# Kernel tuning notes

Measured on AMD Instinct MI355X. Metric: run time of the kernel, lower is better.

The kernel has to match this reference:

```python
"""Hybrid bidirectional encoder trunk: 2 layers of parallel head-group token mixing.

Each layer: adaLN-modulated RMSNorm -> ONE combined input projection whose columns are
partitioned among four mixers (Fourier / 2-D neighbourhood attention / bidirectional
retention / Conformer convolution), each with its own SiLU gate path -> concatenation
over head groups -> ONE output projection -> adaLN gate -> residual add. Final RMSNorm.

Inputs:  x (BATCH, SEQ, D_MODEL) float32, c (BATCH, D_MODEL) float32, plus per-layer
         parameters stacked along a leading DEPTH axis.
Output:  (BATCH, SEQ, D_MODEL)
"""
import jax, jax.numpy as jnp
from jax import lax

D_MODEL = 2048
BATCH = 2
SEQ = 4096
DEPTH = 2

GRID_W = 64
D_MIX = D_MODEL
N_MIXERS = 4
D_GROUP = D_MIX // N_MIXERS
HEAD_DIM = 64
N_NA_HEADS = D_GROUP // HEAD_DIM
N_RET_HEADS = D_GROUP // HEAD_DIM
N_FFT_GROUPS = 4
FFT_GROUP_DIM = D_GROUP // N_FFT_GROUPS
NA_KH_MAX = 8
NA_KW = 16
RET_CHUNK = 128
CONV_WIDTH = 31
ROPE_BASE = 10000.0
EPS = 1e-6
N_IN_PIECES = 13
D_IN = N_IN_PIECES * D_GROUP


def _rmsnorm(x, g):
    xf = x.astype(jnp.float32)
    ms = jnp.mean(xf * xf, axis=-1, keepdims=True)
    return (xf * lax.rsqrt(ms + EPS)).astype(x.dtype) * g


def _fourier_mix(u, w_fft):
    """FNet mixing: Re(2-D DFT over (positions, channels of each 128-wide group)), then linear map."""
    B, S, _ = u.shape
    uf = u.astype(jnp.float32).reshape(B, S, N_FFT_GROUPS, FFT_GROUP_DIM)
    y = jnp.real(jnp.fft.fft2(uf, axes=(1, 3), norm="ortho"))
    return y.reshape(B, S, D_GROUP).astype(u.dtype) @ w_fft


def _neighbourhood_attention(q, k, v, rel_bias):
    """2-D neighbourhood attention over the (ROWS, GRID_W) grid.
    q, k, v: (B, S, D_GROUP); rel_bias: (H, 2*NA_KH_MAX-1, 2*NA_KW-1).
    Key/value rows are gathered per query grid row; the column window is a band."""
    B, S, _ = q.shape
    rows = S // GRID_W
    kh = min(NA_KH_MAX, rows)

    def grid(t):
        return t.reshape(B, rows, GRID_W, N_NA_HEADS, HEAD_DIM)

    qg = grid(q) * (HEAD_DIM ** -0.5)
    kg, vg = grid(k), grid(v)
    r = jnp.arange(rows)
    row_start = jnp.clip(r - kh // 2, 0, rows - kh)
    key_rows = row_start[:, None] + jnp.arange(kh)[None, :]
    kb = kg[:, key_rows]
    vb = vg[:, key_rows]
    col = jnp.arange(GRID_W)
    col_start = jnp.clip(col - NA_KW // 2, 0, GRID_W - NA_KW)
    rel_c = col[None, :] - col_start[:, None]
    col_in = (rel_c >= 0) & (rel_c < NA_KW)
    dc = col[None, :] - col[:, None]
    dr = key_rows - r[:, None]
    bias = rel_bias[:, (dr + NA_KH_MAX - 1)[:, :, None, None],
                    jnp.clip(dc + NA_KW - 1, 0, 2 * NA_KW - 2)[None, None]]
    bias = bias.transpose(0, 1, 3, 2, 4)
    s = jnp.einsum('brqhd,brakhd->bhrqak', qg, kb).astype(jnp.float32)
    s = s + bias[None].astype(jnp.float32)
    s = jnp.where(col_in[:, None, :], s, -jnp.inf)
    p = jax.nn.softmax(s.reshape(B, N_NA_HEADS, rows, GRID_W, kh * GRID_W), axis=-1)
    p = p.reshape(B, N_NA_HEADS, rows, GRID_W, kh, GRID_W).astype(v.dtype)
    o = jnp.einsum('bhrqak,brakhd->brqhd', p, vb)
    return o.reshape(B, S, D_GROUP)


def _rotary(t):
    """Rotary relative-position rotation for retention q/k. t: (B, H, S, Dh) float32."""
    S = t.shape[2]
    half = HEAD_DIM // 2
    inv = ROPE_BASE ** (-jnp.arange(half, dtype=jnp.float32) / half)
    ang = jnp.arange(S, dtype=jnp.float32)[:, None] * inv[None, :]
    cos, sin = jnp.cos(ang), jnp.sin(ang)
    t1, t2 = t[..., :half], t[..., half:]
    return jnp.concatenate([t1 * cos - t2 * sin, t1 * sin + t2 * cos], axis=-1)


def _retention_direction(q, k, v, log_gamma, include_diag):
    """Chunkwise-recurrent retention in one direction. q,k,v: (B,H,S,Dh) f32; log_gamma: (H,)."""
    B, H, S, Dh = q.shape
    C = RET_CHUNK
    n = S // C
    qc = q.reshape(B, H, n, C, Dh)
    kc = k.reshape(B, H, n, C, Dh)
    vc = v.reshape(B, H, n, C, Dh)
    idx = jnp.arange(C, dtype=jnp.float32)
    diff = idx[:, None] - idx[None, :]
    mask = (diff >= 0) if include_diag else (diff > 0)
    lg = log_gamma[:, None, None]
    d_intra = jnp.where(mask, jnp.exp(lg * jnp.where(mask, diff, 0.0)), 0.0)
    scores = jnp.einsum('bhnid,bhnjd->bhnij', qc, kc) * d_intra[None, :, None]
    o_intra = jnp.einsum('bhnij,bhnjd->bhnid', scores, vc)
    k_decay = jnp.exp(log_gamma[:, None] * (C - 1 - idx)[None, :])
    kv = jnp.einsum('bhnjd,bhnje->nbhde', kc * k_decay[None, :, None, :, None], vc)
    chunk_decay = jnp.exp(log_gamma * C)[None, :, None, None]

    def step(state, kv_n):
        return chunk_decay * state + kv_n, state

    _, prev = lax.scan(step, jnp.zeros((B, H, Dh, Dh), jnp.float32), kv)
    q_decay = jnp.exp(log_gamma[:, None] * (idx + 1.0)[None, :])
    o_cross = jnp.einsum('bhnid,nbhde->bhnie', qc * q_decay[None, :, None, :, None], prev)
    return (o_intra + o_cross).reshape(B, H, S, Dh)


def _retention(q, k, v, logit_fwd, logit_bwd):
    """Bidirectional multi-scale retention: forward scan (incl. diagonal) + backward scan
    (strictly later positions) with separate decays, then per-head RMSNorm."""
    B, S, _ = q.shape

    def heads(t):
        return t.astype(jnp.float32).reshape(B, S, N_RET_HEADS, HEAD_DIM).transpose(0, 2, 1, 3)

    qh = _rotary(heads(q)) * (HEAD_DIM ** -0.5)
    kh = _rotary(heads(k))
    vh = heads(v)
    lf = jax.nn.log_sigmoid(logit_fwd.astype(jnp.float32))
    lb = jax.nn.log_sigmoid(logit_bwd.astype(jnp.float32))
    fwd = _retention_direction(qh, kh, vh, lf, True)
    bwd = _retention_direction(qh[:, :, ::-1], kh[:, :, ::-1], vh[:, :, ::-1], lb, False)[:, :, ::-1]
    o = fwd + bwd
    o = o * lax.rsqrt(jnp.mean(o * o, axis=-1, keepdims=True) + EPS)
    return o.transpose(0, 2, 1, 3).reshape(B, S, D_GROUP).astype(q.dtype)


def _conformer_conv(a, b, conv_w, conv_b, ln_g, ln_b, w_pw):
    """GLU -> centred depthwise conv (width 31) -> LayerNorm over channels -> swish -> pointwise."""
    u = a * jax.nn.sigmoid(b)
    y = lax.conv_general_dilated(
        u, conv_w[:, None, :].astype(u.dtype), window_strides=(1,),
        padding=[(CONV_WIDTH // 2, CONV_WIDTH // 2)],
        dimension_numbers=('NWC', 'WIO', 'NWC'), feature_group_count=D_GROUP) + conv_b
    yf = y.astype(jnp.float32)
    mu = jnp.mean(yf, axis=-1, keepdims=True)
    var = jnp.mean((yf - mu) ** 2, axis=-1, keepdims=True)
    y = ((yf - mu) * lax.rsqrt(var + EPS)).astype(u.dtype) * ln_g + ln_b
    return jax.nn.silu(y) @ w_pw


def setup_inputs(seed: int = 0) -> dict:
    key = jax.random.key(seed)
    ks = jax.random.split(key, 17)
    f32 = jnp.float32
    nrm = lambda k, shape, s: jax.random.normal(k, shape, f32) * s
    gam = 1.0 - 2.0 ** (-5.0 - jnp.arange(N_RET_HEADS, dtype=f32))
    ret_logit0 = jnp.log(gam) - jnp.log1p(-gam)
    return {
        "x": nrm(ks[0], (BATCH, SEQ, D_MODEL), 1.0),
        "c": nrm(ks[1], (BATCH, D_MODEL), 1.0),
        "norm_g": 1.0 + nrm(ks[2], (DEPTH, D_MODEL), 0.01),
        "w_ada": nrm(ks[3], (DEPTH, D_MODEL, 3 * D_MODEL), 0.5 * D_MODEL ** -0.5),
        "b_ada": nrm(ks[4], (DEPTH, 3 * D_MODEL), 0.01),
        "w_in": nrm(ks[5], (DEPTH, D_MODEL, D_IN), D_MODEL ** -0.5),
        "w_fft": nrm(ks[6], (DEPTH, D_GROUP, D_GROUP), D_GROUP ** -0.5),
        "na_rel_bias": nrm(ks[7], (DEPTH, N_NA_HEADS, 2 * NA_KH_MAX - 1, 2 * NA_KW - 1), 0.02),
        "ret_logit_fwd": ret_logit0[None] + nrm(ks[8], (DEPTH, N_RET_HEADS), 0.01),
        "ret_logit_bwd": ret_logit0[None] + nrm(ks[9], (DEPTH, N_RET_HEADS), 0.01),
        "conv_w": nrm(ks[10], (DEPTH, CONV_WIDTH, D_GROUP), CONV_WIDTH ** -0.5),
        "conv_b": nrm(ks[11], (DEPTH, D_GROUP), 0.01),
        "conv_ln_g": 1.0 + nrm(ks[12], (DEPTH, D_GROUP), 0.01),
        "conv_ln_b": nrm(ks[13], (DEPTH, D_GROUP), 0.01),
        "conv_w_pw": nrm(ks[14], (DEPTH, D_GROUP, D_GROUP), D_GROUP ** -0.5),
        "w_out": nrm(ks[15], (DEPTH, D_MIX, D_MODEL), D_MIX ** -0.5),
        "final_g": 1.0 + nrm(ks[16], (D_MODEL,), 0.01),
    }


def reference(x, c, norm_g, w_ada, b_ada, w_in, w_fft, na_rel_bias, ret_logit_fwd, ret_logit_bwd,
              conv_w, conv_b, conv_ln_g, conv_ln_b, conv_w_pw, w_out, final_g):
    c_act = jax.nn.silu(c)
    for l in range(DEPTH):
        mod = c_act @ w_ada[l] + b_ada[l]
        shift, scale, gate = jnp.split(mod, 3, axis=-1)
        h = _rmsnorm(x, norm_g[l]) * (1.0 + scale[:, None, :]) + shift[:, None, :]
        z = h @ w_in[l]
        (f_x, f_g, na_q, na_k, na_v, na_g, r_q, r_k, r_v, r_g,
         cv_a, cv_b, cv_g) = jnp.split(z, N_IN_PIECES, axis=-1)
        o_fft = _fourier_mix(f_x, w_fft[l]) * jax.nn.silu(f_g)
        o_na = _neighbourhood_attention(na_q, na_k, na_v, na_rel_bias[l]) * jax.nn.silu(na_g)
        o_ret = _retention(r_q, r_k, r_v, ret_logit_fwd[l], ret_logit_bwd[l]) * jax.nn.silu(r_g)
        o_cv = _conformer_conv(cv_a, cv_b, conv_w[l], conv_b[l], conv_ln_g[l], conv_ln_b[l],
                               conv_w_pw[l]) * jax.nn.silu(cv_g)
        y = jnp.concatenate([o_fft, o_na, o_ret, o_cv], axis=-1) @ w_out[l]
        x = x + gate[:, None, :] * y
    return _rmsnorm(x, final_g)
```

## Files before the change

kernel.hip:

```cpp
#include <hip/hip_runtime.h>
#include <hip/hip_cooperative_groups.h>
#include <cstdio>
#include <cstdint>
namespace cg = cooperative_groups;

#ifndef ONE_LAUNCH
#define ONE_LAUNCH 1
#endif

__device__ __forceinline__ int obid() { int b = (int)blockIdx.x; asm volatile("" : "+s"(b)); return b; }
__device__ __forceinline__ int otid() { int t; asm volatile("v_mov_b32 %0, %1" : "=v"(t) : "v"(threadIdx.x)); return t; }
namespace pg8 {
#define PG8_LAS __attribute__((address_space(3)))
typedef unsigned short bf16_t;
typedef short bf16x8 __attribute__((ext_vector_type(8)));
typedef float f32x4 __attribute__((ext_vector_type(4)));
typedef unsigned u32x4 __attribute__((ext_vector_type(4)));
constexpr int BM = 256, BK = 64, HALF = 128, HTB = HALF * BK * 2, STAGE_BYTES = 8 * HTB, NXCD = 8, WGM = 8;

__host__ __device__ __forceinline__ int lds_byte(int r, int c) { const int st = (r >> 4) * 2 + (c >> 5), rr = r & 15, cc = c & 31, ob = rr * 64 + cc * 2; return st * 1024 + (ob ^ (((ob >> 9) & 1) << 5)); }
__host__ __device__ __forceinline__ void stage_rc(int b, int& R, int& C) { const int st = b / 1024, sb = b % 1024, swz = sb ^ (((sb >> 9) & 1) << 5); R = (st >> 1) * 16 + swz / 64; C = (st & 1) * 32 + (swz % 64) / 2; }
__host__ __device__ __forceinline__ int perm32(int rho) { const int n = rho >> 4, i = rho & 15; return 8 * (i >> 2) + 4 * n + (i & 3); }

struct Unit { int pm, pn, aux, pad; const char* A; const char* B; };
struct Gemm { int lda, ldb, K; };

struct StaticOrder {
    int nM, nN, nwg, G, c;
    __host__ __device__ void init(int M, int N, int G_, int c_) { nM = M / BM; nN = N / BM; nwg = nM * nN; G = G_; c = c_; }
    __device__ bool next(int i, Unit& u) const {
        const long L = (long)i * G + c; if (L >= nwg) return false;
        int wgid = __builtin_amdgcn_readfirstlane((int)L); { const int q = nwg / NXCD, r = nwg % NXCD, xcd = wgid % NXCD, off = wgid / NXCD; wgid = (xcd < r ? xcd * (q + 1) : r * (q + 1) + (xcd - r) * q) + off; }
        const int nig = WGM * nN, gid = wgid / nig, fm = gid * WGM, gsz = (nM - fm) < WGM ? (nM - fm) : WGM;
        u.pm = __builtin_amdgcn_readfirstlane(fm + ((wgid % nig) % gsz)); u.pn = __builtin_amdgcn_readfirstlane((wgid % nig) / gsz); return true;
    }
};

__device__ __forceinline__ unsigned cvt_pk_bf16(float lo, float hi) { unsigned r; asm volatile("v_cvt_pk_bf16_f32 %0, %1, %2" : "=v"(r) : "v"(lo), "v"(hi)); return r; }

template <class Epi, class Sched, bool ALIGN_EPI>
__device__ __forceinline__ void gemm_phase(PG8_LAS unsigned char* lds, const Gemm g, const Sched& S, const Epi& E) {
    const int tid = otid(), wid = __builtin_amdgcn_readfirstlane(tid >> 6), lane = tid & 63, wr = wid >> 2, wc = wid & 3, fr = lane & 15, fq = lane >> 4;
    const int K = g.K, nt = K / BK;
    unsigned voffA[2], voffB[2];
#pragma unroll
    for (int i = 0; i < 2; ++i) { int R, C; stage_rc(tid * 16 + i * 8192, R, C); const int Rb = Epi::PERM ? ((R & ~31) + perm32(R & 31)) : R;
        voffA[i] = (unsigned)(R * g.lda + C) * 2u; voffB[i] = (unsigned)(Rb * g.ldb + C) * 2u; }
    const size_t kstep = (size_t)(BK * 2);
    const size_t hA = (size_t)HALF * g.lda * 2, hB = (size_t)HALF * g.ldb * 2;
    const unsigned ldsw = (unsigned)wid * 1024u;
    const int aoff = lds_byte(wr * 64 + fr, fq * 8), boff = lds_byte(wc * 32 + fr, fq * 8);
#define PG8_SA(b, h) (((b) * 2 + (h)) * HTB)
#define PG8_SB(b, h) ((4 + (b) * 2 + (h)) * HTB)
#define PG8_STAGE(bufoff, gbase, voff) do { _Pragma("unroll") for (int _i = 0; _i < 2; ++_i) \
        __builtin_amdgcn_global_load_lds((const unsigned*)((const char*)(gbase) + (voff)[_i]), (PG8_LAS unsigned*)(lds + (bufoff) + ldsw + _i * 8192), 16, 0, 0); } while (0)
#define PG8_LDA(dst, b, h) do { _Pragma("unroll") for (int m = 0; m < 4; ++m) _Pragma("unroll") for (int k = 0; k < 2; ++k) dst[m][k] = *(const PG8_LAS bf16x8*)(lds + PG8_SA(b, h) + aoff + m * 2048 + k * 1024); } while (0)
#define PG8_LDB(dst, b, h) do { _Pragma("unroll") for (int n = 0; n < 2; ++n) _Pragma("unroll") for (int k = 0; k < 2; ++k) dst[n][k] = *(const PG8_LAS bf16x8*)(lds + PG8_SB(b, h) + boff + n * 2048 + k * 1024); } while (0)
#define PG8_MMA(ai, bj, At, Bt) do { __builtin_amdgcn_s_setprio(1); _Pragma("unroll") for (int m = 0; m < 4; ++m) _Pragma("unroll") for (int n = 0; n < 2; ++n) _Pragma("unroll") for (int k = 0; k < 2; ++k) \
        acc[ai][bj][m][n] = __builtin_amdgcn_mfma_f32_16x16x32_bf16(Bt[n][k], At[m][k], acc[ai][bj][m][n], 0, 0, 0); __builtin_amdgcn_s_setprio(0); } while (0)
#define PG8_WAIT_V(n) asm volatile("s_waitcnt vmcnt(" #n ")" ::: "memory")
#define PG8_WAIT_L(n) asm volatile("s_waitcnt lgkmcnt(" #n ")" ::: "memory")
#define PG8_BAR __builtin_amdgcn_s_barrier()
#define PG8_SCHED __builtin_amdgcn_sched_barrier(0)
    Unit cur, nxt; int ui = 0;
    if (!S.next(0, cur)) return;
    f32x4 acc[2][2][4][2];
#pragma unroll
    for (int a = 0; a < 2; ++a)
#pragma unroll
        for (int b = 0; b < 2; ++b)
#pragma unroll
            for (int m = 0; m < 4; ++m)
#pragma unroll
                for (int n = 0; n < 2; ++n) acc[a][b][m][n] = (f32x4){0.f, 0.f, 0.f, 0.f};
    bf16x8 At[4][2], B0[2][2], B1[2][2];
    const char* cA = cur.A; const char* cB = cur.B;
    PG8_STAGE(PG8_SB(0, 0), cB, voffB); PG8_STAGE(PG8_SB(0, 1), cB + hB, voffB); PG8_STAGE(PG8_SA(0, 0), cA, voffA); PG8_STAGE(PG8_SA(0, 1), cA + hA, voffA);
    if (wr == 1) PG8_BAR;
    PG8_WAIT_V(2); PG8_BAR;
    PG8_STAGE(PG8_SB(1, 0), cB + kstep, voffB); PG8_STAGE(PG8_SA(1, 0), cA + kstep, voffA); PG8_STAGE(PG8_SB(1, 1), cB + hB + kstep, voffB);
    PG8_WAIT_V(6); PG8_BAR;
    for (;;) {
        const bool has_next = S.next(ui + 1, nxt);
        const char* nA = has_next ? nxt.A : cA; const char* nB = has_next ? nxt.B : cB;
        for (int t = 0; t < nt; t += 2) {
            const bool last = (t == nt - 2);
            const char* a1 = cA + (size_t)(t + 1) * kstep;
            const char* a2 = last ? nA : cA + (size_t)(t + 2) * kstep; const char* b2 = last ? nB : cB + (size_t)(t + 2) * kstep;
            const char* a3 = a2 + kstep; const char* b3 = b2 + kstep;
            PG8_LDB(B0, 0, 0); PG8_LDB(B1, 0, 1); PG8_SCHED; PG8_LDA(At, 0, 0); PG8_STAGE(PG8_SA(1, 1), a1 + hA, voffA);
            PG8_WAIT_V(8); PG8_WAIT_L(0); PG8_BAR; PG8_MMA(0, 0, At, B0); PG8_MMA(0, 1, At, B1); PG8_BAR; PG8_SCHED;
            PG8_LDA(At, 0, 1); PG8_STAGE(PG8_SB(0, 0), b2, voffB); PG8_STAGE(PG8_SB(0, 1), b2 + hB, voffB); PG8_STAGE(PG8_SA(0, 0), a2, voffA);
            PG8_WAIT_V(8); PG8_WAIT_L(0); PG8_BAR; PG8_MMA(1, 0, At, B0); PG8_MMA(1, 1, At, B1); PG8_BAR; PG8_SCHED;
            PG8_LDB(B0, 1, 0); PG8_LDB(B1, 1, 1); PG8_SCHED; PG8_LDA(At, 1, 0); PG8_STAGE(PG8_SA(0, 1), a2 + hA, voffA);
            PG8_WAIT_V(8); PG8_WAIT_L(0); PG8_BAR; PG8_MMA(0, 0, At, B0); PG8_MMA(0, 1, At, B1); PG8_BAR; PG8_SCHED;
            PG8_LDA(At, 1, 1); PG8_STAGE(PG8_SB(1, 0), b3, voffB); PG8_STAGE(PG8_SB(1, 1), b3 + hB, voffB); PG8_STAGE(PG8_SA(1, 0), a3, voffA);
            PG8_WAIT_V(8); PG8_WAIT_L(0); PG8_BAR; PG8_MMA(1, 0, At, B0); PG8_MMA(1, 1, At, B1); PG8_BAR; PG8_SCHED;
        }
        if constexpr (ALIGN_EPI) { if (wr == 0) PG8_BAR; }
        E(acc, cur, wr, wc, fr, fq);
        if (!has_next) break;
#pragma unroll
        for (int a = 0; a < 2; ++a)
#pragma unroll
            for (int b = 0; b < 2; ++b)
#pragma unroll
                for (int m = 0; m < 4; ++m)
#pragma unroll
                    for (int n = 0; n < 2; ++n) acc[a][b][m][n] = (f32x4){0.f, 0.f, 0.f, 0.f};
        cur = nxt; cA = nA; cB = nB; ++ui;
        if constexpr (ALIGN_EPI) { if (wr == 1) PG8_BAR; }
    }
    PG8_WAIT_V(0);
    if constexpr (!ALIGN_EPI) { if (wr == 0) PG8_BAR; }
    PG8_BAR;
#undef PG8_SA
#undef PG8_SB
#undef PG8_STAGE
#undef PG8_LDA
#undef PG8_LDB
#undef PG8_MMA
#undef PG8_WAIT_V
#undef PG8_WAIT_L
#undef PG8_BAR
#undef PG8_SCHED
}
}

typedef unsigned short bf16;
typedef float f32x4 __attribute__((ext_vector_type(4)));
typedef unsigned u32x4 __attribute__((ext_vector_type(4)));
typedef unsigned u32x2 __attribute__((ext_vector_type(2)));
constexpr int NB = 2, SEQ = 4096, DM = 2048, MTOK = NB * SEQ, DIN = 6656, DG = 512, NL = 2;
constexpr int LDS_BYTES = 147456;
constexpr int NTHR = 512;

constexpr int WROWS = 7680;
constexpr size_t WS_WIN = 0;
constexpr size_t WS_WOUT = WS_WIN + (size_t)NL * WROWS * DM * 2;
constexpr size_t WS_WCS = WS_WOUT + (size_t)NL * DM * DM * 2;
constexpr size_t WS_WFXB = WS_WCS + (size_t)NL * 1024 * DG * 2;
constexpr size_t WS_WPW = WS_WFXB + (size_t)NL * DM * DG * 2;
constexpr size_t WS_DFT = WS_WPW + (size_t)NL * DG * DG * 2;
constexpr size_t WS_ROPE = WS_DFT + (size_t)SEQ * 2 * SEQ * 2;
constexpr size_t WS_MOD = WS_ROPE + (size_t)SEQ * 32 * 8;
constexpr size_t WS_U = WS_MOD + 131072;
constexpr size_t WS_Z = WS_U + (size_t)4 * MTOK * DG * 4;
constexpr size_t WS_PQT = WS_Z + (size_t)MTOK * DIN * 2;
constexpr size_t WS_CVH = WS_PQT + (size_t)NB * DG * 2 * SEQ * 2;
constexpr size_t WS_CAT = WS_CVH + (size_t)MTOK * DG * 2;
constexpr size_t WS_KV = WS_CAT + (size_t)MTOK * DM * 2;
constexpr size_t WS_BAR = WS_KV + (size_t)2 * NB * 8 * 32 * 4096 * 4;
constexpr size_t WS_END = WS_BAR + 16384;

struct Params {
    const float* x; const float* c; const float* norm_g; const float* w_ada; const float* b_ada; const float* w_in; const float* w_fft; const float* na_bias;
    const float* rl_f; const float* rl_b; const float* conv_w; const float* conv_b; const float* ln_g; const float* ln_b; const float* w_pw; const float* w_out; const float* final_g;
    float* out; unsigned char* ws; int ph_lo, ph_hi;
};

#if defined(__HIP_DEVICE_COMPILE__)
typedef const __attribute__((address_space(4))) Params* KParams;
__device__ __forceinline__ KParams kparams() { KParams k = (KParams)__builtin_amdgcn_kernarg_segment_ptr(); asm volatile("" : "+s"(k)); return k; }
#else
typedef const Params* KParams;
__device__ __forceinline__ KParams kparams() { return nullptr; }
#endif
__device__ __forceinline__ unsigned f2bf(float f) { unsigned u = __float_as_uint(f); return (u + 0x7fffu + ((u >> 16) & 1u)) >> 16; }
__device__ __forceinline__ unsigned pk2(float lo, float hi) { return f2bf(lo) | (f2bf(hi) << 16); }
__device__ __forceinline__ float bf2f(bf16 b) { return __uint_as_float((unsigned)b << 16); }
__device__ __forceinline__ float bflo(unsigned u) { return __uint_as_float(u << 16); }
__device__ __forceinline__ float bfhi(unsigned u) { return __uint_as_float(u & 0xffff0000u); }
__device__ __forceinline__ float silu_f(float v) { return v / (1.f + __expf(-v)); }
__device__ __forceinline__ float wave_sum(float v) {
#pragma unroll
    for (int o = 1; o < 64; o <<= 1) v += __shfl_xor(v, o);
    return v;
}
__device__ __forceinline__ float wave_max(float v) {
#pragma unroll
    for (int o = 1; o < 64; o <<= 1) v = fmaxf(v, __shfl_xor(v, o));
    return v;
}

struct SchedS {
    pg8::StaticOrder o; const char* A; const char* B; size_t ta, tb;
    __device__ __forceinline__ bool next(int i, pg8::Unit& u) const { if (!o.next(i, u)) return false; u.A = A + (size_t)u.pm * ta; u.B = B + (size_t)u.pn * tb; u.aux = 0; return true; }
};
__device__ __forceinline__ SchedS make_sched(const void* A, int lda, const void* B, int ldb, int M, int N, int shift = 0) {
    SchedS s; s.o.init(M, N, (int)gridDim.x, (int)((obid() + gridDim.x - shift) % gridDim.x)); s.A = (const char*)A; s.B = (const char*)B; s.ta = (size_t)256 * lda * 2; s.tb = (size_t)256 * ldb * 2; return s;
}
struct SchedZ {
    pg8::StaticOrder o; const char* A; const char* B; int late;
    __device__ __forceinline__ bool next(int i, pg8::Unit& u) const { if (!o.next(i, u)) return false; const int jn = u.pn;
        u.pn = late ? (jn < 2 ? 2 + jn : 22 + jn) : (jn < 20 ? jn + 4 : jn + 6);
        u.A = A + (size_t)u.pm * (256 * DM * 2); u.B = B + (size_t)u.pn * (256 * DM * 2); u.aux = 0; return true; }
};
struct SchedDFT {
    const char* A; const char* B; int G, c;
    __device__ __forceinline__ bool next(int i, pg8::Unit& u) const {
        const int L = __builtin_amdgcn_readfirstlane(i * G + c); if (L >= 256) return false;
        const int sub = L >> 5, t = L & 31; u.pm = t >> 1; u.pn = t & 1; u.aux = sub;
        u.A = A + (size_t)((u.pm << 22) + ((sub & 3) << 12)); u.B = B + (size_t)(((sub >> 2) << 23) + (u.pn << 22) + ((sub & 3) << 12)); return true;
    }
};

struct EpiZ {
    static constexpr bool PERM = true;
    bf16* O; int ldc;
    __device__ __forceinline__ void operator()(const pg8::f32x4 (&acc)[2][2][4][2], const pg8::Unit& u, int wr, int wc, int fr, int fq) const {
        const int row0 = u.pm * 256 + wr * 64 + fr, col0 = u.pn * 256 + wc * 32 + 8 * fq;
#pragma unroll
        for (int ai = 0; ai < 2; ++ai)
#pragma unroll
            for (int m = 0; m < 4; ++m) { bf16* rowp = O + (size_t)(row0 + ai * 128 + m * 16) * ldc + col0;
#pragma unroll
                for (int bj = 0; bj < 2; ++bj) { const pg8::f32x4 v0 = acc[ai][bj][m][0], v1 = acc[ai][bj][m][1]; u32x4 w;
                    w.x = pg8::cvt_pk_bf16(v0[0], v0[1]); w.y = pg8::cvt_pk_bf16(v0[2], v0[3]); w.z = pg8::cvt_pk_bf16(v1[0], v1[1]); w.w = pg8::cvt_pk_bf16(v1[2], v1[3]);
                    *(u32x4*)(rowp + bj * 128) = w; } }
    }
};
struct EpiZ2 {
    static constexpr bool PERM = true;
    bf16* O; bf16* PQ;
    __device__ __forceinline__ void operator()(const pg8::f32x4 (&acc)[2][2][4][2], const pg8::Unit& u, int wr, int wc, int fr, int fq) const {
        const int row0 = u.pm * 256 + wr * 64 + fr;
        if (u.pn < 26) { const int col0 = u.pn * 256 + wc * 32 + 8 * fq;
#pragma unroll
            for (int ai = 0; ai < 2; ++ai)
#pragma unroll
                for (int m = 0; m < 4; ++m) { bf16* rowp = O + (size_t)(row0 + ai * 128 + m * 16) * DIN + col0;
#pragma unroll
                    for (int bj = 0; bj < 2; ++bj) { const pg8::f32x4 v0 = acc[ai][bj][m][0], v1 = acc[ai][bj][m][1]; u32x4 w;
                        w.x = pg8::cvt_pk_bf16(v0[0], v0[1]); w.y = pg8::cvt_pk_bf16(v0[2], v0[3]); w.z = pg8::cvt_pk_bf16(v1[0], v1[1]); w.w = pg8::cvt_pk_bf16(v1[2], v1[3]);
                        *(u32x4*)(rowp + bj * 128) = w; } }
        } else { const int np0 = (u.pn - 26) * 256 + wc * 32 + 8 * fq;
#pragma unroll
            for (int bj = 0; bj < 2; ++bj) { const int np = np0 + bj * 128, pq = np >> 9, n = np & 511;
#pragma unroll
                for (int ai = 0; ai < 2; ++ai)
#pragma unroll
                    for (int m = 0; m < 4; ++m) { const int row = row0 + ai * 128 + m * 16, b = row >> 12, sq = row & 4095;
                        bf16* dst = PQ + ((size_t)(b * 512 + n) * 2 + pq) * 4096 + sq;
#pragma unroll
                        for (int nn = 0; nn < 2; ++nn)
#pragma unroll
                            for (int j = 0; j < 4; ++j) dst[(size_t)(4 * nn + j) * 8192] = (bf16)f2bf(acc[ai][bj][m][nn][j]); } }
        }
    }
};
struct EpiGate {
    static constexpr bool PERM = true;
    bf16* O; const bf16* Z; int coff, goff;
    __device__ __forceinline__ void operator()(const pg8::f32x4 (&acc)[2][2][4][2], const pg8::Unit& u, int wr, int wc, int fr, int fq) const {
        const int row0 = u.pm * 256 + wr * 64 + fr, col0 = u.pn * 256 + wc * 32 + 8 * fq;
#pragma unroll
        for (int ai = 0; ai < 2; ++ai)
#pragma unroll
            for (int m = 0; m < 4; ++m) { const size_t row = (size_t)(row0 + ai * 128 + m * 16);
#pragma unroll
                for (int bj = 0; bj < 2; ++bj) { const pg8::f32x4 v0 = acc[ai][bj][m][0], v1 = acc[ai][bj][m][1];
                    const u32x4 gz = *(const u32x4*)(Z + row * DIN + goff + col0 + bj * 128); u32x4 w;
                    w.x = pg8::cvt_pk_bf16(v0[0] * silu_f(bflo(gz.x)), v0[1] * silu_f(bfhi(gz.x))); w.y = pg8::cvt_pk_bf16(v0[2] * silu_f(bflo(gz.y)), v0[3] * silu_f(bfhi(gz.y)));
                    w.z = pg8::cvt_pk_bf16(v1[0] * silu_f(bflo(gz.z)), v1[1] * silu_f(bfhi(gz.z))); w.w = pg8::cvt_pk_bf16(v1[2] * silu_f(bflo(gz.w)), v1[3] * silu_f(bfhi(gz.w)));
                    *(u32x4*)(O + row * DM + coff + col0 + bj * 128) = w; } }
    }
};
struct EpiPart {
    static constexpr bool PERM = false;
    float* P;
    __device__ __forceinline__ void operator()(const pg8::f32x4 (&acc)[2][2][4][2], const pg8::Unit& u, int wr, int wc, int fr, int fq) const {
        const int row0 = u.pm * 256 + wr * 64 + fr, col0 = u.pn * 256 + wc * 32 + 4 * fq;
        float* base = P + (size_t)u.aux * 4096 * 512;
#pragma unroll
        for (int ai = 0; ai < 2; ++ai)
#pragma unroll
            for (int m = 0; m < 4; ++m) { float* rowp = base + (size_t)(row0 + ai * 128 + m * 16) * 512 + col0;
#pragma unroll
                for (int bj = 0; bj < 2; ++bj)
#pragma unroll
                    for (int n = 0; n < 2; ++n) *(pg8::f32x4*)(rowp + bj * 128 + n * 16) = acc[ai][bj][m][n]; }
    }
};
struct EpiRes {
    static constexpr bool PERM = false;
    const float* xin; float* xout; const float* gate;
    __device__ __forceinline__ void operator()(const pg8::f32x4 (&acc)[2][2][4][2], const pg8::Unit& u, int wr, int wc, int fr, int fq) const {
        const int row0 = u.pm * 256 + wr * 64 + fr, col0 = u.pn * 256 + wc * 32 + 4 * fq;
        const float* gp = gate + (size_t)(u.pm >> 4) * 6144 + col0;
        pg8::f32x4 gv[2][2];
#pragma unroll
        for (int bj = 0; bj < 2; ++bj)
#pragma unroll
            for (int n = 0; n < 2; ++n) gv[bj][n] = *(const pg8::f32x4*)(gp + bj * 128 + n * 16);
#pragma unroll
        for (int ai = 0; ai < 2; ++ai)
#pragma unroll
            for (int m = 0; m < 4; ++m) { const size_t ro = (size_t)(row0 + ai * 128 + m * 16) * DM + col0;
#pragma unroll
                for (int bj = 0; bj < 2; ++bj)
#pragma unroll
                    for (int n = 0; n < 2; ++n) { const pg8::f32x4 xi = *(const pg8::f32x4*)(xin + ro + bj * 128 + n * 16);
                        *(pg8::f32x4*)(xout + ro + bj * 128 + n * 16) = xi + gv[bj][n] * acc[ai][bj][m][n]; } }
    }
};

struct TPItem { const float* src; bf16* dst; int N, K; };
__device__ __forceinline__ TPItem tp_decode(const Params& p, int it, int tid) {
    constexpr int T_IN = 32 * 96, T_OUT = 32 * 32, T_S = 64, T_L = T_IN + T_OUT + T_S;
    const int l = it / T_L; int r = it % T_L; const float* W; bf16* WT; int K, N, kb, nb;
    if (r < T_IN) { W = p.w_in + (size_t)l * DM * DIN; WT = (bf16*)(p.ws + WS_WIN) + (size_t)l * WROWS * DM; K = DM; N = DIN; kb = r / 96; nb = 8 + r % 96; }
    else if (r < T_IN + T_OUT) { r -= T_IN; W = p.w_out + (size_t)l * DM * DM; WT = (bf16*)(p.ws + WS_WOUT) + (size_t)l * DM * DM; K = DM; N = DM; kb = r >> 5; nb = r & 31; }
    else { r -= T_IN + T_OUT; W = p.w_pw + (size_t)l * DG * DG; WT = (bf16*)(p.ws + WS_WPW) + (size_t)l * DG * DG; K = DG; N = DG; kb = r >> 3; nb = r & 7; }
    TPItem t; t.N = N; t.K = K;
    t.src = W + (size_t)(kb * 64 + (tid >> 4)) * N + nb * 64 + (tid & 15) * 4;
    t.dst = WT + (size_t)(nb * 64 + (tid >> 3)) * K + kb * 64 + (tid & 7) * 8;
    return t;
}
__device__ __forceinline__ void tp_store(const TPItem& t, int tid, const f32x4& v0, const f32x4& v1, float* scr) {
    { const int kk = tid >> 4, nn = (tid & 15) * 4;
      scr[kk * 65 + nn] = v0[0]; scr[kk * 65 + nn + 1] = v0[1]; scr[kk * 65 + nn + 2] = v0[2]; scr[kk * 65 + nn + 3] = v0[3];
      scr[(kk + 32) * 65 + nn] = v1[0]; scr[(kk + 32) * 65 + nn + 1] = v1[1]; scr[(kk + 32) * 65 + nn + 2] = v1[2]; scr[(kk + 32) * 65 + nn + 3] = v1[3]; }
    __syncthreads();
    { const int n = tid >> 3, kc = (tid & 7) * 8; const float* s = scr + kc * 65 + n; u32x4 o;
      o.x = pk2(s[0], s[65]); o.y = pk2(s[2 * 65], s[3 * 65]); o.z = pk2(s[4 * 65], s[5 * 65]); o.w = pk2(s[6 * 65], s[7 * 65]);
      *(u32x4*)t.dst = o; }
    __syncthreads();
}

__device__ __forceinline__ void ph_prologue(const Params& p_, unsigned char* lds) {
    const Params p = *kparams(); (void)p_;
    const int tid = otid(), lane = tid & 63, wave = tid >> 6, G = gridDim.x, bid = obid();
    float* scr = (float*)lds;
    { constexpr int T_TOT = NL * (32 * 96 + 32 * 32 + 64);
      int it = bid; TPItem cur; f32x4 a0, a1;
      if (it < T_TOT) { cur = tp_decode(p, it, tid); a0 = *(const f32x4*)cur.src; a1 = *(const f32x4*)(cur.src + (size_t)32 * cur.N); }
      while (it < T_TOT) { const int nit = it + G; TPItem nxt = cur; f32x4 b0 = a0, b1 = a1;
          if (nit < T_TOT) { nxt = tp_decode(p, nit, tid); b0 = *(const f32x4*)nxt.src; b1 = *(const f32x4*)(nxt.src + (size_t)32 * nxt.N); }
          tp_store(cur, tid, a0, a1, scr);
          cur = nxt; a0 = b0; a1 = b1; it = nit; } }
    { bf16* Wfx = (bf16*)(p.ws + WS_WFXB);
      for (int e = bid * NTHR + tid; e < NL * DM * DG / 8; e += G * NTHR) { const int l = e >> 17, r = e & 131071, k = r >> 6, c8 = (r & 63) * 8;
          const float* src = p.w_in + ((size_t)l * DM + k) * DIN + c8; const f32x4 a = *(const f32x4*)src, b4 = *(const f32x4*)(src + 4);
          u32x4 o; o.x = pk2(a[0], a[1]); o.y = pk2(a[2], a[3]); o.z = pk2(b4[0], b4[1]); o.w = pk2(b4[2], b4[3]);
          *(u32x4*)(Wfx + ((size_t)l * DM + k) * DG + c8) = o; } }
    { float* Wl = (float*)lds; float* tr = Wl + 128 * 65; bf16* Wcs = (bf16*)(p.ws + WS_WCS);
      for (int t2 = G - 1 - bid; t2 < 256; t2 += G) {
          const int t = t2 >> 1, ch = t2 & 1, l = t >> 6, pq = (t >> 5) & 1, g = (t >> 3) & 3, n0 = (t & 7) * 64;
#pragma unroll
          for (int i = 0; i < 4; ++i) { const int m = (tid >> 4) + 32 * i, nn = (tid & 15) * 4;
              const f32x4 v = *(const f32x4*)(p.w_fft + ((size_t)l * DG + g * 128 + m) * DG + n0 + nn);
              Wl[m * 65 + nn] = v[0]; Wl[m * 65 + nn + 1] = v[1]; Wl[m * 65 + nn + 2] = v[2]; Wl[m * 65 + nn + 3] = v[3]; }
          if (tid < 128) tr[tid] = pq ? sinpif((float)tid * (1.f / 64.f)) : cospif((float)tid * (1.f / 64.f));
          __syncthreads();
          const int nn = tid >> 3, cc = ch * 64 + (tid & 7) * 8; float acc[8];
#pragma unroll
          for (int i = 0; i < 8; ++i) acc[i] = 0.f;
#pragma unroll 4
          for (int m = 0; m < 128; ++m) { const float w = Wl[m * 65 + nn];
#pragma unroll
              for (int i = 0; i < 8; ++i) acc[i] += tr[((cc + i) * m) & 127] * w; }
          const float nrm = 0.0013810679320049757f;
          u32x4 o0;
          o0.x = pk2(acc[0] * nrm, acc[1] * nrm); o0.y = pk2(acc[2] * nrm, acc[3] * nrm); o0.z = pk2(acc[4] * nrm, acc[5] * nrm); o0.w = pk2(acc[6] * nrm, acc[7] * nrm);
          *(u32x4*)(Wcs + ((size_t)l * 1024 + pq * 512 + n0 + nn) * DG + g * 128 + cc) = o0;
          __syncthreads();
      } }
    __syncthreads();
    float* cosT = (float*)(lds + 32768); float* sinT = (float*)(lds + 49152); float* ca = (float*)(lds + 65536); float* red = (float*)(lds + 81920);
    for (int j = tid; j < 4096; j += NTHR) { cosT[j] = cospif((float)j * (1.f / 2048.f)); sinT[j] = sinpif((float)j * (1.f / 2048.f)); }
    for (int j = tid; j < 4096; j += NTHR) { const float cv = p.c[j]; ca[j] = cv / (1.f + expf(-cv)); }
    __syncthreads();
    bf16* DFT = (bf16*)(p.ws + WS_DFT);
    for (int k = bid; k < 4096; k += G) {
#pragma unroll
        for (int cc = 0; cc < 2; ++cc) { const int kk0 = (tid + cc * NTHR) * 8; float v[8];
#pragma unroll
            for (int j = 0; j < 8; ++j) { const int kk = kk0 + j, idx = (k * (kk & 4095)) & 4095; v[j] = (kk < 4096) ? cosT[idx] : -sinT[idx]; }
            u32x4 o; o.x = pk2(v[0], v[1]); o.y = pk2(v[2], v[3]); o.z = pk2(v[4], v[5]); o.w = pk2(v[6], v[7]);
            *(u32x4*)(DFT + (size_t)k * 8192 + kk0) = o; }
    }
    { float2* rope = (float2*)(p.ws + WS_ROPE);
      for (int e = bid * NTHR + tid; e < 4096 * 32; e += G * NTHR) { const int s = e >> 5, i = e & 31;
          const float inv = (float)pow(10000.0, -(double)i / 32.0); const float ang = (float)s * inv;
          double sn, cs; sincos((double)ang, &sn, &cs); rope[e] = make_float2((float)cs, (float)sn); } }
    float* mod = (float*)(p.ws + WS_MOD);
    for (int t = bid; t < 192; t += G) {
        const int l = t / 96, col = (t % 96) * 64 + lane; const float* W = p.w_ada + (size_t)l * DM * 6144 + col;
        float a0 = 0.f, a1 = 0.f;
        for (int k0 = wave * 256; k0 < wave * 256 + 256; k0 += 32) { float wv[32];
#pragma unroll
            for (int j = 0; j < 32; ++j) wv[j] = W[(size_t)(k0 + j) * 6144];
#pragma unroll
            for (int j = 0; j < 32; ++j) { a0 += ca[k0 + j] * wv[j]; a1 += ca[2048 + k0 + j] * wv[j]; } }
        red[(wave * 2 + 0) * 64 + lane] = a0; red[(wave * 2 + 1) * 64 + lane] = a1;
        __syncthreads();
        if (wave < 2) { float s = 0.f;
#pragma unroll
            for (int w = 0; w < 8; ++w) s += red[(w * 2 + wave) * 64 + lane];
            mod[(size_t)(l * 2 + wave) * 6144 + col] = s + p.b_ada[l * 6144 + col]; }
        __syncthreads();
    }
}

__device__ __forceinline__ void ph_norm(const Params& p_, int l) {
    const Params p = *kparams(); (void)p_;
    const int tid = otid(), lane = tid & 63, wave = tid >> 6;
    const float* xin = (l == 0) ? p.x : p.out; bf16* h = (bf16*)(p.ws + WS_U); const float* mod = (const float*)(p.ws + WS_MOD);
    for (int row = obid() * 8 + wave; row < MTOK; row += gridDim.x * 8) {
        const f32x4* xr = (const f32x4*)(xin + (size_t)row * DM) + lane; f32x4 v[8]; float ss = 0.f;
#pragma unroll
        for (int j = 0; j < 8; ++j) { v[j] = xr[64 * j]; ss += (v[j][0] * v[j][0] + v[j][1] * v[j][1]) + (v[j][2] * v[j][2] + v[j][3] * v[j][3]); }
        ss = wave_sum(ss); const float rstd = rsqrtf(ss * (1.f / DM) + 1e-6f);
        const float* md = mod + (size_t)(l * 2 + (row >> 12)) * 6144; const float* g = p.norm_g + l * DM;
#pragma unroll
        for (int j = 0; j < 8; ++j) { const int col = (64 * j + lane) * 4;
            const f32x4 g4 = *(const f32x4*)(g + col), sh = *(const f32x4*)(md + col), sc = *(const f32x4*)(md + 2048 + col);
            const f32x4 o = (v[j] * rstd * g4) * (sc + 1.f) + sh; u32x2 w; w.x = pk2(o[0], o[1]); w.y = pk2(o[2], o[3]);
            *(u32x2*)(h + (size_t)row * DM + col) = w; }
    }
}
__device__ __forceinline__ void ph_final(const Params& p_) {
    const Params p = *kparams(); (void)p_;
    const int tid = otid(), lane = tid & 63, wave = tid >> 6;
    for (int row = obid() * 8 + wave; row < MTOK; row += gridDim.x * 8) {
        f32x4* xr = (f32x4*)(p.out + (size_t)row * DM) + lane; f32x4 v[8]; float ss = 0.f;
#pragma unroll
        for (int j = 0; j < 8; ++j) { v[j] = xr[64 * j]; ss += (v[j][0] * v[j][0] + v[j][1] * v[j][1]) + (v[j][2] * v[j][2] + v[j][3] * v[j][3]); }
        ss = wave_sum(ss); const float rstd = rsqrtf(ss * (1.f / DM) + 1e-6f);
#pragma unroll
        for (int j = 0; j < 8; ++j) { const int col = (64 * j + lane) * 4; const f32x4 g4 = *(const f32x4*)(p.final_g + col); xr[64 * j] = v[j] * rstd * g4; }
    }
}

#ifndef REP_PRO
#define REP_PRO 1
#endif
#ifndef REP_NORM
#define REP_NORM 1
#endif
#ifndef REP_Z
#define REP_Z 1
#endif
#ifndef REP_MIX
#define REP_MIX 1
#endif
#ifndef REP_P3
#define REP_P3 1
#endif
#ifndef REP_R2
#define REP_R2 1
#endif
#ifndef REP_CMB
#define REP_CMB 1
#endif
#ifndef REP_FFT
#define REP_FFT 1
#endif
#ifndef REP_OUT
#define REP_OUT 1
#endif
#ifndef REP_SUB
#define REP_SUB 1
#endif

#ifndef REP_R1
#define REP_R1 1
#endif
#ifndef REP_NA
#define REP_NA 1
#endif
#ifndef REP_CV
#define REP_CV 1
#endif
#ifndef REP_F1
#define REP_F1 1
#endif
#define REPEAT(n) for (int rep_ = 0; rep_ < (n); ++rep_)
typedef short bf16x8v __attribute__((ext_vector_type(8)));
__device__ __forceinline__ bf16x8v mk8(unsigned a, unsigned b, unsigned c, unsigned d) { u32x4 v = {a, b, c, d}; return __builtin_bit_cast(bf16x8v, v); }
#define MFMA16(a, b, c) __builtin_amdgcn_mfma_f32_16x16x32_bf16(a, b, c, 0, 0, 0)
constexpr int R_QS = 0, R_KS = 18432, R_VT = 36864, R_KTF = 54272, R_KTB = 71680, R_STF = 89088, R_STB = 98304;

template <bool R2>
__device__ __forceinline__ void ret_stage(const Params& p_, int b, int h, int n, unsigned char* lds, float l2f, float l2b) {
    const Params p = *kparams(); (void)p_;
    const int tid = otid(), j = tid >> 2, c4 = tid & 3, s = n * 128 + j;
    const bf16* Z = (const bf16*)(p.ws + WS_Z); const bf16* zr = Z + (size_t)(b * SEQ + s) * DIN;
    const f32x4* rp = (const f32x4*)((const float2*)(p.ws + WS_ROPE) + s * 32 + c4 * 8);
    float cs[8], sn[8];
#pragma unroll
    for (int i = 0; i < 4; ++i) { const f32x4 r = rp[i]; cs[2 * i] = r[0]; sn[2 * i] = r[1]; cs[2 * i + 1] = r[2]; sn[2 * i + 1] = r[3]; }
    bf16* KS = (bf16*)(lds + R_KS); bf16* VT = (bf16*)(lds + R_VT);
    { const u32x4 ka = *(const u32x4*)(zr + 7 * DG + h * 64 + c4 * 8), kb = *(const u32x4*)(zr + 7 * DG + h * 64 + 32 + c4 * 8);
      const unsigned kau[4] = {ka.x, ka.y, ka.z, ka.w}, kbu[4] = {kb.x, kb.y, kb.z, kb.w};
      float k1[8], k2[8];
#pragma unroll
      for (int i = 0; i < 4; ++i) { const float a0 = bflo(kau[i]), a1 = bfhi(kau[i]), b0 = bflo(kbu[i]), b1 = bfhi(kbu[i]);
          k1[2 * i] = a0 * cs[2 * i] - b0 * sn[2 * i]; k2[2 * i] = a0 * sn[2 * i] + b0 * cs[2 * i];
          k1[2 * i + 1] = a1 * cs[2 * i + 1] - b1 * sn[2 * i + 1]; k2[2 * i + 1] = a1 * sn[2 * i + 1] + b1 * cs[2 * i + 1]; }
      u32x4 o1, o2; o1.x = pk2(k1[0], k1[1]); o1.y = pk2(k1[2], k1[3]); o1.z = pk2(k1[4], k1[5]); o1.w = pk2(k1[6], k1[7]);
      o2.x = pk2(k2[0], k2[1]); o2.y = pk2(k2[2], k2[3]); o2.z = pk2(k2[4], k2[5]); o2.w = pk2(k2[6], k2[7]);
      *(u32x4*)(KS + j * 72 + c4 * 8) = o1; *(u32x4*)(KS + j * 72 + 32 + c4 * 8) = o2;
      if (!R2) { bf16* KTF = (bf16*)(lds + R_KTF); bf16* KTB = (bf16*)(lds + R_KTB);
          const float df = exp2f(l2f * (float)(127 - j)), db = exp2f(l2b * (float)j);
#pragma unroll
          for (int i = 0; i < 8; ++i) { KTF[(c4 * 8 + i) * 136 + j] = (bf16)f2bf(k1[i] * df); KTF[(32 + c4 * 8 + i) * 136 + j] = (bf16)f2bf(k2[i] * df);
              KTB[(c4 * 8 + i) * 136 + j] = (bf16)f2bf(k1[i] * db); KTB[(32 + c4 * 8 + i) * 136 + j] = (bf16)f2bf(k2[i] * db); } } }
    { const u32x4 va = *(const u32x4*)(zr + 8 * DG + h * 64 + c4 * 16), vb = *(const u32x4*)(zr + 8 * DG + h * 64 + c4 * 16 + 8);
      const unsigned vu[8] = {va.x, va.y, va.z, va.w, vb.x, vb.y, vb.z, vb.w};
#pragma unroll
      for (int i = 0; i < 8; ++i) { VT[(c4 * 16 + 2 * i) * 136 + j] = (bf16)(vu[i] & 0xffffu); VT[(c4 * 16 + 2 * i + 1) * 136 + j] = (bf16)(vu[i] >> 16); } }
    if (R2) { bf16* QS = (bf16*)(lds + R_QS);
      const u32x4 qa = *(const u32x4*)(zr + 6 * DG + h * 64 + c4 * 8), qb = *(const u32x4*)(zr + 6 * DG + h * 64 + 32 + c4 * 8);
      const unsigned qau[4] = {qa.x, qa.y, qa.z, qa.w}, qbu[4] = {qb.x, qb.y, qb.z, qb.w};
      float q1[8], q2[8];
#pragma unroll
      for (int i = 0; i < 4; ++i) { const float a0 = bflo(qau[i]), a1 = bfhi(qau[i]), b0 = bflo(qbu[i]), b1 = bfhi(qbu[i]);
          q1[2 * i] = (a0 * cs[2 * i] - b0 * sn[2 * i]) * 0.125f; q2[2 * i] = (a0 * sn[2 * i] + b0 * cs[2 * i]) * 0.125f;
          q1[2 * i + 1] = (a1 * cs[2 * i + 1] - b1 * sn[2 * i + 1]) * 0.125f; q2[2 * i + 1] = (a1 * sn[2 * i + 1] + b1 * cs[2 * i + 1]) * 0.125f; }
      u32x4 o1, o2; o1.x = pk2(q1[0], q1[1]); o1.y = pk2(q1[2], q1[3]); o1.z = pk2(q1[4], q1[5]); o1.w = pk2(q1[6], q1[7]);
      o2.x = pk2(q2[0], q2[1]); o2.y = pk2(q2[2], q2[3]); o2.z = pk2(q2[4], q2[5]); o2.w = pk2(q2[6], q2[7]);
      *(u32x4*)(QS + j * 72 + c4 * 8) = o1; *(u32x4*)(QS + j * 72 + 32 + c4 * 8) = o2; }
}

__device__ __forceinline__ void ret1_task(const Params& p_, int l, int task, unsigned char* lds) {
    const Params p = *kparams(); (void)p_;
    const int n = task & 31, h = (task >> 5) & 7, b = task >> 8;
    const float xf = p.rl_f[l * 8 + h], xb = p.rl_b[l * 8 + h];
    const float l2f = -log1pf(expf(-xf)) * 1.4426950408889634f, l2b = -log1pf(expf(-xb)) * 1.4426950408889634f;
    ret_stage<false>(p, b, h, n, lds, l2f, l2b);
    __syncthreads();
    const int tid = otid(), lane = tid & 63, w = tid >> 6, fr = lane & 15, fq = lane >> 4, dir = w >> 2, et = w & 3;
    const bf16* VT = (const bf16*)(lds + R_VT); const bf16* KT = (const bf16*)(lds + (dir ? R_KTB : R_KTF));
    bf16x8v a[4];
#pragma unroll
    for (int ks = 0; ks < 4; ++ks) a[ks] = *(const bf16x8v*)(VT + (16 * et + fr) * 136 + 32 * ks + 8 * fq);
    float* dst = (float*)(p.ws + WS_KV) + ((size_t)((dir * 2 + b) * 8 + h) * 32 + n) * 4096;
#pragma unroll
    for (int dt = 0; dt < 4; ++dt) { f32x4 acc = {0.f, 0.f, 0.f, 0.f};
#pragma unroll
        for (int ks = 0; ks < 4; ++ks) { const bf16x8v bfr = *(const bf16x8v*)(KT + (16 * dt + fr) * 136 + 32 * ks + 8 * fq); acc = MFMA16(a[ks], bfr, acc); }
#pragma unroll
        for (int r = 0; r < 4; ++r) dst[(16 * et + 4 * fq + r) * 64 + 16 * dt + fr] = acc[r]; }
    __syncthreads();
}

__device__ __forceinline__ void ret2_task(const Params& p_, int l, int task, unsigned char* lds) {
    const Params p = *kparams(); (void)p_;
    const int n = task & 31, h = (task >> 5) & 7, b = task >> 8;
    const float xf = p.rl_f[l * 8 + h], xb = p.rl_b[l * 8 + h];
    const float l2f = -log1pf(expf(-xf)) * 1.4426950408889634f, l2b = -log1pf(expf(-xb)) * 1.4426950408889634f;
    ret_stage<true>(p, b, h, n, lds, l2f, l2b);
    const int tid = otid(), lane = tid & 63, w = tid >> 6, fr = lane & 15, fq = lane >> 4;
    {
      const float gfC = exp2f(l2f * 128.f), gbC = exp2f(l2b * 128.f);
      const float* KVf = (const float*)(p.ws + WS_KV) + ((size_t)((0 * 2 + b) * 8 + h) * 32) * 4096 + tid * 8;
      const float* KVb = (const float*)(p.ws + WS_KV) + ((size_t)((1 * 2 + b) * 8 + h) * 32) * 4096 + tid * 8;
      f32x4 f0 = {0.f, 0.f, 0.f, 0.f}, f1 = f0, g0 = f0, g1 = f0;
      float cw[4]; cw[0] = 1.f;
      { const float g2 = gfC * gfC; float c1 = gfC, c2 = g2, c3 = g2 * gfC; const float g4 = g2 * g2; float c0 = 1.f;
        int m = n - 1;
        for (; m >= 3; m -= 4) { const f32x4 a0 = *(const f32x4*)(KVf + (size_t)m * 4096), a1 = *(const f32x4*)(KVf + (size_t)m * 4096 + 4), b0 = *(const f32x4*)(KVf + (size_t)(m - 1) * 4096), b1 = *(const f32x4*)(KVf + (size_t)(m - 1) * 4096 + 4),
              c0v = *(const f32x4*)(KVf + (size_t)(m - 2) * 4096), c1v = *(const f32x4*)(KVf + (size_t)(m - 2) * 4096 + 4), d0v = *(const f32x4*)(KVf + (size_t)(m - 3) * 4096), d1v = *(const f32x4*)(KVf + (size_t)(m - 3) * 4096 + 4);
            f0 += a0 * c0 + b0 * c1 + c0v * c2 + d0v * c3; f1 += a1 * c0 + b1 * c1 + c1v * c2 + d1v * c3; c0 *= g4; c1 *= g4; c2 *= g4; c3 *= g4; }
        for (; m >= 0; --m) { const f32x4 x0 = *(const f32x4*)(KVf + (size_t)m * 4096), x1 = *(const f32x4*)(KVf + (size_t)m * 4096 + 4); f0 += x0 * c0; f1 += x1 * c0; c0 *= gfC; } }
      { const float g2 = gbC * gbC; float c0 = 1.f, c1 = gbC, c2 = g2, c3 = g2 * gbC; const float g4 = g2 * g2;
        int m = n + 1;
        for (; m + 3 < 32; m += 4) { const f32x4 a0 = *(const f32x4*)(KVb + (size_t)m * 4096), a1 = *(const f32x4*)(KVb + (size_t)m * 4096 + 4), b0 = *(const f32x4*)(KVb + (size_t)(m + 1) * 4096), b1 = *(const f32x4*)(KVb + (size_t)(m + 1) * 4096 + 4),
              c0v = *(const f32x4*)(KVb + (size_t)(m + 2) * 4096), c1v = *(const f32x4*)(KVb + (size_t)(m + 2) * 4096 + 4), d0v = *(const f32x4*)(KVb + (size_t)(m + 3) * 4096), d1v = *(const f32x4*)(KVb + (size_t)(m + 3) * 4096 + 4);
            g0 += a0 * c0 + b0 * c1 + c0v * c2 + d0v * c3; g1 += a1 * c0 + b1 * c1 + c1v * c2 + d1v * c3; c0 *= g4; c1 *= g4; c2 *= g4; c3 *= g4; }
        for (; m < 32; ++m) { const f32x4 x0 = *(const f32x4*)(KVb + (size_t)m * 4096), x1 = *(const f32x4*)(KVb + (size_t)m * 4096 + 4); g0 += x0 * c0; g1 += x1 * c0; c0 *= gbC; } }
      (void)cw;
      const int e = tid >> 3, d0 = (tid & 7) * 8; u32x4 o;
      o.x = pk2(f0[0], f0[1]); o.y = pk2(f0[2], f0[3]); o.z = pk2(f1[0], f1[1]); o.w = pk2(f1[2], f1[3]); *(u32x4*)((bf16*)(lds + R_STF) + e * 72 + d0) = o;
      o.x = pk2(g0[0], g0[1]); o.y = pk2(g0[2], g0[3]); o.z = pk2(g1[0], g1[1]); o.w = pk2(g1[2], g1[3]); *(u32x4*)((bf16*)(lds + R_STB) + e * 72 + d0) = o; }
    __syncthreads();
    const bf16* QS = (const bf16*)(lds + R_QS); const bf16* KS = (const bf16*)(lds + R_KS); const bf16* VT = (const bf16*)(lds + R_VT);
    const bf16* STF = (const bf16*)(lds + R_STF); const bf16* STB = (const bf16*)(lds + R_STB);
    bf16x8v qf[2];
#pragma unroll
    for (int ks = 0; ks < 2; ++ks) qf[ks] = *(const bf16x8v*)(QS + (16 * w + fr) * 72 + 32 * ks + 8 * fq);
    const int ai = 16 * w + fr;
    unsigned pp[8][2];
#pragma unroll
    for (int jt = 0; jt < 8; ++jt) { f32x4 acc = {0.f, 0.f, 0.f, 0.f};
#pragma unroll
        for (int ks = 0; ks < 2; ++ks) { const bf16x8v kf = *(const bf16x8v*)(KS + (16 * jt + fr) * 72 + 32 * ks + 8 * fq); acc = MFMA16(kf, qf[ks], acc); }
        float sc[4];
#pragma unroll
        for (int r = 0; r < 4; ++r) { const int aj = 16 * jt + 4 * fq + r; const float wg = (aj <= ai) ? exp2f(l2f * (float)(ai - aj)) : exp2f(l2b * (float)(aj - ai)); sc[r] = acc[r] * wg; }
        pp[jt][0] = pk2(sc[0], sc[1]); pp[jt][1] = pk2(sc[2], sc[3]); }
    const float qdf = exp2f(l2f * (float)(ai + 1)), qdb = exp2f(l2b * (float)(128 - ai));
    f32x4 tot[4]; float ss = 0.f;
#pragma unroll
    for (int et = 0; et < 4; ++et) { f32x4 o = {0.f, 0.f, 0.f, 0.f}, cfa = o, cba = o;
#pragma unroll
        for (int t = 0; t < 4; ++t) { const u32x2 vlo = *(const u32x2*)(VT + (16 * et + fr) * 136 + 32 * t + 4 * fq), vhi = *(const u32x2*)(VT + (16 * et + fr) * 136 + 32 * t + 16 + 4 * fq);
            o = MFMA16(mk8(vlo.x, vlo.y, vhi.x, vhi.y), mk8(pp[2 * t][0], pp[2 * t][1], pp[2 * t + 1][0], pp[2 * t + 1][1]), o); }
#pragma unroll
        for (int ks = 0; ks < 2; ++ks) { const bf16x8v sf = *(const bf16x8v*)(STF + (16 * et + fr) * 72 + 32 * ks + 8 * fq), sb = *(const bf16x8v*)(STB + (16 * et + fr) * 72 + 32 * ks + 8 * fq);
            cfa = MFMA16(sf, qf[ks], cfa); cba = MFMA16(sb, qf[ks], cba); }
        tot[et] = o + cfa * qdf + cba * qdb;
        ss += (tot[et][0] * tot[et][0] + tot[et][1] * tot[et][1]) + (tot[et][2] * tot[et][2] + tot[et][3] * tot[et][3]); }
    ss += __shfl_xor(ss, 16); ss += __shfl_xor(ss, 32);
    const float rs = rsqrtf(ss * (1.f / 64.f) + 1e-6f);
    const size_t tok = (size_t)b * SEQ + n * 128 + ai;
    const bf16* Z = (const bf16*)(p.ws + WS_Z); bf16* CAT = (bf16*)(p.ws + WS_CAT);
#pragma unroll
    for (int et = 0; et < 4; ++et) { const u32x2 gz = *(const u32x2*)(Z + tok * DIN + 9 * DG + h * 64 + 16 * et + 4 * fq); u32x2 o;
        o.x = pk2(tot[et][0] * rs * silu_f(bflo(gz.x)), tot[et][1] * rs * silu_f(bfhi(gz.x))); o.y = pk2(tot[et][2] * rs * silu_f(bflo(gz.y)), tot[et][3] * rs * silu_f(bfhi(gz.y)));
        *(u32x2*)(CAT + tok * DM + 1024 + h * 64 + 16 * et + 4 * fq) = o; }
    __syncthreads();
}

__device__ __forceinline__ void na2_task(const Params& p_, int l, int task, unsigned char* lds) {
    const Params p = *kparams(); (void)p_;
    const int tid = otid(), lane = tid & 63, w = tid >> 6, fr = lane & 15, fq = lane >> 4;
    const int hp = task & 3, rq = (task >> 2) & 63, b = task >> 8;
    const int row_start = min(max(rq - 4, 0), 56);
    const bf16* Z = (const bf16*)(p.ws + WS_Z); bf16* CAT = (bf16*)(p.ws + WS_CAT);
    bf16* VT = (bf16*)lds; float* BI = (float*)(lds + 133120);
    for (int i = tid; i < 930; i += NTHR) BI[i] = p.na_bias[(size_t)(l * 8 + hp * 2) * 465 + i];
    { const int pair = lane & 31, chunk = (lane >> 5) + 2 * (w & 3), hh = w >> 2, h = hp * 2 + hh;
      unsigned* VTd = (unsigned*)(VT + (size_t)hh * 64 * 520);
#pragma unroll 2
      for (int a = 0; a < 8; ++a) {
          const size_t tok = (size_t)b * SEQ + (row_start + a) * 64 + 2 * pair;
          const bf16* src = Z + tok * DIN + 4 * DG + h * 64 + chunk * 8;
          const u32x4 x = *(const u32x4*)src, y = *(const u32x4*)(src + DIN);
          const unsigned xu[4] = {x.x, x.y, x.z, x.w}, yu[4] = {y.x, y.y, y.z, y.w};
#pragma unroll
          for (int i = 0; i < 4; ++i) { VTd[(chunk * 8 + 2 * i) * 260 + a * 32 + pair] = (xu[i] & 0xffffu) | (yu[i] << 16);
              VTd[(chunk * 8 + 2 * i + 1) * 260 + a * 32 + pair] = (xu[i] >> 16) | (yu[i] & 0xffff0000u); } } }
    __syncthreads();
    const int hh = w >> 2, h = hp * 2 + hh, qb = w & 3, ct0 = (qb >= 2) ? 1 : 0;
    const int c = 16 * qb + fr; const size_t qtok = (size_t)b * SEQ + rq * 64 + c;
    bf16x8v qf[2];
#pragma unroll
    for (int ks = 0; ks < 2; ++ks) qf[ks] = *(const bf16x8v*)(Z + qtok * DIN + 2 * DG + h * 64 + 32 * ks + 8 * fq);
    const int col_start = min(max(c - 8, 0), 48);
    const float* bi = BI + hh * 465;
    float sc[24][4]; float mx = -1e30f;
#pragma unroll
    for (int a = 0; a < 8; ++a)
#pragma unroll
        for (int ci = 0; ci < 3; ++ci) { const int kt = a * 3 + ci;
            const size_t ktok = (size_t)b * SEQ + (row_start + a) * 64 + 16 * (ct0 + ci) + fr;
            f32x4 acc = {0.f, 0.f, 0.f, 0.f};
#pragma unroll
            for (int ks = 0; ks < 2; ++ks) { const bf16x8v kf = *(const bf16x8v*)(Z + ktok * DIN + 3 * DG + h * 64 + 32 * ks + 8 * fq); acc = MFMA16(kf, qf[ks], acc); }
            const int dr = row_start + a - rq;
#pragma unroll
            for (int r = 0; r < 4; ++r) { const int kc = 16 * (ct0 + ci) + 4 * fq + r, rel = kc - col_start, dc = kc - c;
                float v = acc[r] * 0.125f + bi[(dr + 7) * 31 + min(max(dc + 15, 0), 30)];
                v = (rel >= 0 && rel < 16) ? v : -1e30f; sc[kt][r] = v; mx = fmaxf(mx, v); } }
    mx = fmaxf(mx, __shfl_xor(mx, 16)); mx = fmaxf(mx, __shfl_xor(mx, 32));
    float sum = 0.f; unsigned pp[24][2];
#pragma unroll
    for (int kt = 0; kt < 24; ++kt) { const float e0 = __expf(sc[kt][0] - mx), e1 = __expf(sc[kt][1] - mx), e2 = __expf(sc[kt][2] - mx), e3 = __expf(sc[kt][3] - mx);
        sum += (e0 + e1) + (e2 + e3); pp[kt][0] = pk2(e0, e1); pp[kt][1] = pk2(e2, e3); }
    sum += __shfl_xor(sum, 16); sum += __shfl_xor(sum, 32);
    const float inv = 1.f / sum;
    const bf16* VTh = VT + (size_t)hh * 64 * 520;
#pragma unroll
    for (int dt = 0; dt < 4; ++dt) { f32x4 o = {0.f, 0.f, 0.f, 0.f};
#pragma unroll
        for (int t = 0; t < 12; ++t) { const int k0 = 2 * t, k1 = 2 * t + 1, a0 = k0 / 3, c0 = k0 % 3, a1 = k1 / 3, c1 = k1 % 3;
            const u32x2 vlo = *(const u32x2*)(VTh + (16 * dt + fr) * 520 + a0 * 64 + 16 * (ct0 + c0) + 4 * fq), vhi = *(const u32x2*)(VTh + (16 * dt + fr) * 520 + a1 * 64 + 16 * (ct0 + c1) + 4 * fq);
            o = MFMA16(mk8(vlo.x, vlo.y, vhi.x, vhi.y), mk8(pp[k0][0], pp[k0][1], pp[k1][0], pp[k1][1]), o); }
        const u32x2 gz = *(const u32x2*)(Z + qtok * DIN + 5 * DG + h * 64 + 16 * dt + 4 * fq); u32x2 ov;
        ov.x = pk2(o[0] * inv * silu_f(bflo(gz.x)), o[1] * inv * silu_f(bfhi(gz.x))); ov.y = pk2(o[2] * inv * silu_f(bflo(gz.y)), o[3] * inv * silu_f(bfhi(gz.y)));
        *(u32x2*)(CAT + qtok * DM + 512 + h * 64 + 16 * dt + 4 * fq) = ov; }
    __syncthreads();
}

__device__ __forceinline__ void conv_task(const Params& p_, int l, int task, unsigned char* lds) {
    const Params p = *kparams(); (void)p_;
    const int tid = otid(), lane = tid & 63, wave = tid >> 6;
    float* us = (float*)lds; float* ys = us + 46 * 512;
    const bf16* Z = (const bf16*)(p.ws + WS_Z);
    const int b = task >> 8, t0 = (task & 255) * 16;
#pragma unroll
    for (int it = 0; it < 6; ++it) { const int idx = tid + it * NTHR, tt = idx >> 6, cc = (idx & 63) * 8, tok = t0 - 15 + tt;
        if (idx < 46 * 64) { f32x4 u0 = {0.f, 0.f, 0.f, 0.f}, u1 = u0;
            if (tok >= 0 && tok < SEQ) { const bf16* zr = Z + (size_t)(b * SEQ + tok) * DIN; const u32x4 a = *(const u32x4*)(zr + 10 * DG + cc), g = *(const u32x4*)(zr + 11 * DG + cc);
                u0[0] = bflo(a.x) / (1.f + __expf(-bflo(g.x))); u0[1] = bfhi(a.x) / (1.f + __expf(-bfhi(g.x))); u0[2] = bflo(a.y) / (1.f + __expf(-bflo(g.y))); u0[3] = bfhi(a.y) / (1.f + __expf(-bfhi(g.y)));
                u1[0] = bflo(a.z) / (1.f + __expf(-bflo(g.z))); u1[1] = bfhi(a.z) / (1.f + __expf(-bfhi(g.z))); u1[2] = bflo(a.w) / (1.f + __expf(-bflo(g.w))); u1[3] = bfhi(a.w) / (1.f + __expf(-bfhi(g.w))); }
            *(f32x4*)(us + tt * 512 + cc) = u0; *(f32x4*)(us + tt * 512 + cc + 4) = u1; } }
    float w[31];
#pragma unroll
    for (int k = 0; k < 31; ++k) w[k] = p.conv_w[(size_t)(l * 31 + k) * DG + tid];
    const float cb = p.conv_b[l * DG + tid];
    __syncthreads();
    for (int t = 0; t < 16; ++t) { float acc = cb;
#pragma unroll
        for (int k = 0; k < 31; ++k) acc += w[k] * us[(t + k) * 512 + tid];
        ys[t * 512 + tid] = acc; }
    __syncthreads();
#pragma unroll
    for (int tw = 0; tw < 2; ++tw) { const int t = wave + 8 * tw; float v[8]; float s = 0.f;
#pragma unroll
        for (int j = 0; j < 8; ++j) { v[j] = ys[t * 512 + lane + 64 * j]; s += v[j]; }
        const float mu = wave_sum(s) * (1.f / 512.f); float q = 0.f;
#pragma unroll
        for (int j = 0; j < 8; ++j) { v[j] -= mu; q += v[j] * v[j]; }
        const float rstd = rsqrtf(wave_sum(q) * (1.f / 512.f) + 1e-6f);
        bf16* orow = (bf16*)(p.ws + WS_CVH) + (size_t)(b * SEQ + t0 + t) * DG;
#pragma unroll
        for (int j = 0; j < 8; ++j) { const int ch = lane + 64 * j; const float y = v[j] * rstd * p.ln_g[l * DG + ch] + p.ln_b[l * DG + ch]; orow[ch] = (bf16)f2bf(silu_f(y)); } }
    __syncthreads();
}

__device__ __forceinline__ void ph_mixA(const Params& p, int l, unsigned char* lds) {
    const int G = gridDim.x, bid = obid();
    for (int t = bid; t < 512 * REP_R1; t += G) ret1_task(p, l, t & 511, lds);
    if (G == 256 && REP_NA == 1) {
        if (bid < 128) na2_task(p, l, bid, lds);
        else for (int i = 0; i < 3; ++i) na2_task(p, l, 128 + (bid - 128) * 3 + i, lds);
    } else for (int t = bid; t < 512 * REP_NA; t += G) na2_task(p, l, t & 511, lds);
    for (int t = bid; t < 512 * REP_CV; t += G) conv_task(p, l, t & 511, lds);
}

__device__ __forceinline__ void ph_combine(const Params& p_) {
    const Params p = *kparams(); (void)p_;
    const float* part = (const float*)(p.ws + WS_U); bf16* CAT = (bf16*)(p.ws + WS_CAT); const bf16* Z = (const bf16*)(p.ws + WS_Z);
    for (int e = obid() * NTHR + otid(); e < MTOK * DG / 4; e += gridDim.x * NTHR) {
        const int row = e >> 7, c4 = (e & 127) * 4, b = row >> 12, k = row & 4095;
        f32x4 s = {0.f, 0.f, 0.f, 0.f};
#pragma unroll
        for (int ks = 0; ks < 4; ++ks) s += *(const f32x4*)(part + ((size_t)((b * 4 + ks) * 4096 + k)) * 512 + c4);
        const u32x2 gz = *(const u32x2*)(Z + (size_t)row * DIN + DG + c4);
        u32x2 w; w.x = pk2(s[0] * silu_f(bflo(gz.x)), s[1] * silu_f(bfhi(gz.x))); w.y = pk2(s[2] * silu_f(bflo(gz.y)), s[3] * silu_f(bfhi(gz.y)));
        *(u32x2*)(CAT + (size_t)row * DM + c4) = w;
    }
}

#define XB_TMO      128
#define XB_XCNT(j)  (256  + 64 * (j))
#define XB_XSUB(j)  (1280 + 64 * (j))
#define XB_XGEN(j)  (2304 + 64 * (j))
#define XB_TOP      3328
#define XB_TOPGEN   3392
#define XCD_BAR_WORDS 3456
#define XB_SPIN_CAP (1u << 20)
__device__ __forceinline__ unsigned xb_ld(unsigned* p)              { return __hip_atomic_load(p, __ATOMIC_RELAXED, __HIP_MEMORY_SCOPE_AGENT); }
__device__ __forceinline__ unsigned xb_add(unsigned* p, unsigned v) { return __hip_atomic_fetch_add(p, v, __ATOMIC_RELAXED, __HIP_MEMORY_SCOPE_AGENT); }
__device__ __forceinline__ unsigned xb_xcc_id() { return (unsigned)__builtin_amdgcn_s_getreg((3 << 11) | 20) & 0xFu; }
#define XB_SPIN(cond, bar) do { unsigned _sp = 0; while (cond) { __builtin_amdgcn_s_sleep(1); \
    if ((++_sp & 255u) == 0u) { if (xb_ld(&(bar)[XB_TMO])) break; if (_sp > XB_SPIN_CAP) { atomicAdd(&(bar)[XB_TMO], 1u); break; } } } } while (0)
struct XcdBarrier { unsigned* bar; unsigned x; volatile PG8_LAS unsigned* st; };
__device__ __forceinline__ XcdBarrier xcd_barrier_post(unsigned* bar, volatile PG8_LAS unsigned* st) {
    XcdBarrier b; b.bar = bar; b.x = xb_xcc_id(); b.st = st;
    if (otid() == 0) (void)xb_add(&bar[XB_XCNT(b.x)], 1u);
    return b;
}
__device__ __forceinline__ void xcd_barrier_complete(unsigned* bar, unsigned x, unsigned& nloc, unsigned& nx) {
    const unsigned G = gridDim.x * gridDim.y * gridDim.z;
    unsigned sum, cnt, mine, sp = 0u;
    for (;;) {
        sum = 0u; cnt = 0u; mine = 0u;
#pragma unroll
        for (unsigned j = 0; j < 16; ++j) { const unsigned c = xb_ld(&bar[XB_XCNT(j)]); sum += c; cnt += (c > 0u) ? 1u : 0u; mine = (j == x) ? c : mine; }
        if (sum == G) break;
        __builtin_amdgcn_s_sleep(1);
        if ((++sp & 255u) == 0u) { if (xb_ld(&bar[XB_TMO])) break; if (sp > XB_SPIN_CAP) { atomicAdd(&bar[XB_TMO], 1u); break; } }
    }
    nloc = mine > 0u ? mine : 1u; nx = cnt > 0u ? cnt : 1u;
}
__device__ __forceinline__ void xcd_barrier(const XcdBarrier& b) {
    asm volatile("s_waitcnt vmcnt(0)" ::: "memory");
    __syncthreads();
    if (otid() == 0) {
        unsigned* bar = b.bar;
        __builtin_amdgcn_s_waitcnt(0);
        unsigned nloc = b.st[0], nx = b.st[1];
        if (nloc == 0u) { xcd_barrier_complete(bar, b.x, nloc, nx); b.st[0] = nloc; b.st[1] = nx; }
        const unsigned old = xb_add(&bar[XB_XSUB(b.x)], 1u);
        const unsigned gen = old / nloc;
        if (old + 1u == (gen + 1u) * nloc) {
            __builtin_amdgcn_fence(__ATOMIC_RELEASE, "agent");
            asm volatile("s_waitcnt vmcnt(0)" ::: "memory");
            const unsigned og = xb_add(&bar[XB_TOP], 1u);
            const unsigned tg = og / nx;
            if (og + 1u == (tg + 1u) * nx) xb_add(&bar[XB_TOPGEN], 1u);
            else XB_SPIN(xb_ld(&bar[XB_TOPGEN]) == tg, bar);
            __builtin_amdgcn_fence(__ATOMIC_ACQUIRE, "agent");
            xb_add(&bar[XB_XGEN(b.x)], 1u);
            asm volatile("s_waitcnt vmcnt(0)" ::: "memory");
        } else {
            XB_SPIN(xb_ld(&bar[XB_XGEN(b.x)]) == gen, bar);
            __builtin_amdgcn_fence(__ATOMIC_ACQUIRE, "agent");
            asm volatile("s_waitcnt vmcnt(0)" ::: "memory");
        }
    }
    __syncthreads();
}

constexpr int NPH = 14;
__global__ void __launch_bounds__(NTHR) mega(Params p) {
    extern __shared__ __attribute__((aligned(16))) unsigned char lds[];
    cg::grid_group grid = cg::this_grid();
    PG8_LAS unsigned char* ldsl = (PG8_LAS unsigned char*)lds;
    const int lo = p.ph_lo, hi = p.ph_hi;
#define IN(k) (lo <= (k) && (k) < hi)
#define SEAM(k) do { if (IN(k) && IN((k) + 1)) { xcd_barrier(xb); } } while (0)
    bf16* Zb = (bf16*)(kparams()->ws + WS_Z); bf16* CAT = (bf16*)(kparams()->ws + WS_CAT);
    volatile PG8_LAS unsigned* xst = (volatile PG8_LAS unsigned*)(ldsl + LDS_BYTES - 16);
    { const int t0_ = otid(); if (t0_ < 4) xst[t0_] = 0u; }
    __syncthreads();
    XcdBarrier xb = xcd_barrier_post((unsigned*)(kparams()->ws + WS_BAR), xst);
    if (p.ph_lo < 0) grid.sync();
    if (IN(0)) REPEAT(REP_PRO) { ph_prologue(p, lds); __syncthreads(); }
    SEAM(0);
    if (IN(0) && IN(1)) for (int r_ = 1; r_ < REP_SUB; ++r_) xcd_barrier(xb);
#pragma unroll
    for (int l = 0; l < NL; ++l) {
        const int pb = 1 + 6 * l;
        const char* Wl = (const char*)(kparams()->ws + WS_WIN + (size_t)l * WROWS * DM * 2);
        if (IN(pb)) {
            if (l == 0) {
#pragma unroll
                for (int ll = 0; ll < NL; ++ll) {
                    SchedS S = make_sched(kparams()->ws + WS_WCS + (size_t)ll * 1024 * DG * 2, DG, kparams()->ws + WS_WFXB + (size_t)ll * DM * DG * 2, DG, 1024, DM, 32 * ll);
                    EpiZ E{(bf16*)(kparams()->ws + WS_WIN + ((size_t)ll * WROWS + 6656) * DM * 2), DM};
                    pg8::gemm_phase<EpiZ, SchedS, true>(ldsl, pg8::Gemm{DG, DG, DG}, S, E);
                }
            }
            REPEAT(REP_NORM) ph_norm(p, l);
        }
        SEAM(pb);
        if (IN(pb + 1)) REPEAT(REP_Z) {
            SchedZ S; S.o.init(MTOK, 24 * 256, (int)gridDim.x, obid()); S.A = (const char*)(kparams()->ws + WS_U); S.B = Wl; S.late = 0;
            EpiZ2 E{Zb, (bf16*)(kparams()->ws + WS_PQT)};
            pg8::gemm_phase<EpiZ2, SchedZ, true>(ldsl, pg8::Gemm{DM, DM, DM}, S, E);
        }
        SEAM(pb + 1);
        if (IN(pb + 2)) {
            {
                SchedZ S; S.o.init(MTOK, 4 * 256, (int)gridDim.x, obid()); S.A = (const char*)(kparams()->ws + WS_U); S.B = Wl; S.late = 1;
                EpiZ2 E{Zb, (bf16*)(kparams()->ws + WS_PQT)};
                pg8::gemm_phase<EpiZ2, SchedZ, true>(ldsl, pg8::Gemm{DM, DM, DM}, S, E);
            }
            REPEAT(REP_MIX) ph_mixA(p, l, lds);
        }
        SEAM(pb + 2);
        if (IN(pb + 3)) REPEAT(REP_P3) {
            { SchedDFT S{(const char*)(kparams()->ws + WS_DFT), (const char*)(kparams()->ws + WS_PQT), (int)gridDim.x, obid()};
              EpiPart E{(float*)(kparams()->ws + WS_U)};
              pg8::gemm_phase<EpiPart, SchedDFT, true>(ldsl, pg8::Gemm{8192, 8192, 2048}, S, E); }
            { SchedS S = make_sched(kparams()->ws + WS_CVH, DG, kparams()->ws + WS_WPW + (size_t)l * DG * DG * 2, DG, MTOK, DG);
              EpiGate E{CAT, Zb, 1536, 12 * DG};
              pg8::gemm_phase<EpiGate, SchedS, true>(ldsl, pg8::Gemm{DG, DG, DG}, S, E); }
            for (int t = obid(); t < 512 * REP_R2; t += gridDim.x) ret2_task(p, l, t & 511, lds);
        }
        SEAM(pb + 3);
        if (IN(pb + 4)) REPEAT(REP_CMB) ph_combine(p);
        SEAM(pb + 4);
        if (IN(pb + 5)) REPEAT(l == 0 ? REP_OUT : 1) {
            SchedS S = make_sched(CAT, DM, kparams()->ws + WS_WOUT + (size_t)l * DM * DM * 2, DM, MTOK, DM);
            EpiRes E{(l == 0) ? kparams()->x : kparams()->out, kparams()->out, (const float*)(kparams()->ws + WS_MOD) + (size_t)l * 2 * 6144 + 4096};
            pg8::gemm_phase<EpiRes, SchedS, true>(ldsl, pg8::Gemm{DM, DM, DM}, S, E);
        }
        SEAM(pb + 5);
    }
    if (IN(NPH - 1)) ph_final(p);
#undef IN
#undef SEAM
}

extern "C" void kernel_launch(void* const* d_in, const int* in_sizes, int n_in, void* d_out, int out_size, void* d_ws, size_t ws_size, hipStream_t stream) {
    static int grid_blocks = 0;
    if (grid_blocks == 0) {
        if (n_in != 17 || ws_size < WS_END) { fprintf(stderr, "kernel_launch: n_in %d ws %zu (need %zu)\n", n_in, ws_size, (size_t)WS_END); grid_blocks = -1; return; }
        int dev = 0, cus = 0, per_cu = 0;
        hipGetDevice(&dev); hipDeviceGetAttribute(&cus, hipDeviceAttributeMultiprocessorCount, dev);
        if (hipFuncSetAttribute((const void*)mega, hipFuncAttributeMaxDynamicSharedMemorySize, LDS_BYTES) != hipSuccess) { fprintf(stderr, "hipFuncSetAttribute failed\n"); grid_blocks = -1; return; }
        if (hipOccupancyMaxActiveBlocksPerMultiprocessor(&per_cu, (const void*)mega, NTHR, LDS_BYTES) != hipSuccess || per_cu < 1) { fprintf(stderr, "occupancy query: %d\n", per_cu); per_cu = 1; }
        (void)hipGetLastError();
        grid_blocks = cus * 1;
    }
    if (grid_blocks < 0) return;
    Params p{};
    p.x = (const float*)d_in[0]; p.c = (const float*)d_in[1]; p.norm_g = (const float*)d_in[2]; p.w_ada = (const float*)d_in[3]; p.b_ada = (const float*)d_in[4];
    p.w_in = (const float*)d_in[5]; p.w_fft = (const float*)d_in[6]; p.na_bias = (const float*)d_in[7]; p.rl_f = (const float*)d_in[8]; p.rl_b = (const float*)d_in[9];
    p.conv_w = (const float*)d_in[10]; p.conv_b = (const float*)d_in[11]; p.ln_g = (const float*)d_in[12]; p.ln_b = (const float*)d_in[13]; p.w_pw = (const float*)d_in[14];
    p.w_out = (const float*)d_in[15]; p.final_g = (const float*)d_in[16];
    p.out = (float*)d_out; p.ws = (unsigned char*)d_ws;
#if ONE_LAUNCH
    if (hipMemsetAsync((char*)d_ws + WS_BAR, 0, 16384, stream) != hipSuccess) { fprintf(stderr, "memset of the barrier words failed\n"); return; }
    p.ph_lo = 0; p.ph_hi = NPH;
    void* args[] = {&p};
    hipError_t e = hipLaunchCooperativeKernel((const void*)mega, dim3(grid_blocks), dim3(NTHR), args, LDS_BYTES, stream);
    if (e != hipSuccess) fprintf(stderr, "cooperative launch failed: %s (grid %d)\n", hipGetErrorString(e), grid_blocks);
#else
    for (int ph = 0; ph < NPH; ++ph) { p.ph_lo = ph; p.ph_hi = ph + 1; hipLaunchKernelGGL(mega, dim3(grid_blocks), dim3(NTHR), LDS_BYTES, stream, p); }
#endif
}
```

Baseline: 1.287 ms.

## Move DFT GEMM into mixer phase, merge combine, and batch global loads

Measured after the change: 1.242 ms. 1.04x faster.

```diff
diff --git a/kernel.hip b/kernel.hip
--- a/kernel.hip
+++ b/kernel.hip
@@ -145,6 +145,7 @@
 constexpr size_t WS_ROPE = WS_DFT + (size_t)SEQ * 2 * SEQ * 2;
 constexpr size_t WS_MOD = WS_ROPE + (size_t)SEQ * 32 * 8;
 constexpr size_t WS_U = WS_MOD + 131072;
+constexpr size_t WS_PART = WS_U + (size_t)MTOK * DM * 2;
 constexpr size_t WS_Z = WS_U + (size_t)4 * MTOK * DG * 4;
 constexpr size_t WS_PQT = WS_Z + (size_t)MTOK * DIN * 2;
 constexpr size_t WS_CVH = WS_PQT + (size_t)NB * DG * 2 * SEQ * 2;
@@ -199,9 +200,10 @@
 struct SchedDFT {
     const char* A; const char* B; int G, c;
     __device__ __forceinline__ bool next(int i, pg8::Unit& u) const {
-        const int L = __builtin_amdgcn_readfirstlane(i * G + c); if (L >= 256) return false;
+        if (c < 0) return false;
+        const int L = __builtin_amdgcn_readfirstlane(i * G + c); if (L >= 128) return false;
         const int sub = L >> 5, t = L & 31; u.pm = t >> 1; u.pn = t & 1; u.aux = sub;
-        u.A = A + (size_t)((u.pm << 22) + ((sub & 3) << 12)); u.B = B + (size_t)(((sub >> 2) << 23) + (u.pn << 22) + ((sub & 3) << 12)); return true;
+        u.A = A + (size_t)((u.pm << 22) + ((sub & 1) << 13)); u.B = B + (size_t)(((sub >> 1) << 23) + (u.pn << 22) + ((sub & 1) << 13)); return true;
     }
 };
 
@@ -391,6 +393,7 @@
         for (int k0 = wave * 256; k0 < wave * 256 + 256; k0 += 32) { float wv[32];
 #pragma unroll
             for (int j = 0; j < 32; ++j) wv[j] = W[(size_t)(k0 + j) * 6144];
+            asm volatile("" ::: "memory");
 #pragma unroll
             for (int j = 0; j < 32; ++j) { a0 += ca[k0 + j] * wv[j]; a1 += ca[2048 + k0 + j] * wv[j]; } }
         red[(wave * 2 + 0) * 64 + lane] = a0; red[(wave * 2 + 1) * 64 + lane] = a1;
@@ -488,11 +491,19 @@
     const int tid = otid(), j = tid >> 2, c4 = tid & 3, s = n * 128 + j;
     const bf16* Z = (const bf16*)(p.ws + WS_Z); const bf16* zr = Z + (size_t)(b * SEQ + s) * DIN;
     const f32x4* rp = (const f32x4*)((const float2*)(p.ws + WS_ROPE) + s * 32 + c4 * 8);
+    f32x4 rr[4];
+#pragma unroll
+    for (int i = 0; i < 4; ++i) rr[i] = rp[i];
+    const u32x4 ka = *(const u32x4*)(zr + 7 * DG + h * 64 + c4 * 8), kb = *(const u32x4*)(zr + 7 * DG + h * 64 + 32 + c4 * 8);
+    const u32x4 va = *(const u32x4*)(zr + 8 * DG + h * 64 + c4 * 16), vb = *(const u32x4*)(zr + 8 * DG + h * 64 + c4 * 16 + 8);
+    u32x4 qa = ka, qb = kb;
+    if (R2) { qa = *(const u32x4*)(zr + 6 * DG + h * 64 + c4 * 8); qb = *(const u32x4*)(zr + 6 * DG + h * 64 + 32 + c4 * 8); }
+    asm volatile("" ::: "memory");
     float cs[8], sn[8];
 #pragma unroll
-    for (int i = 0; i < 4; ++i) { const f32x4 r = rp[i]; cs[2 * i] = r[0]; sn[2 * i] = r[1]; cs[2 * i + 1] = r[2]; sn[2 * i + 1] = r[3]; }
+    for (int i = 0; i < 4; ++i) { const f32x4 r = rr[i]; cs[2 * i] = r[0]; sn[2 * i] = r[1]; cs[2 * i + 1] = r[2]; sn[2 * i + 1] = r[3]; }
     bf16* KS = (bf16*)(lds + R_KS); bf16* VT = (bf16*)(lds + R_VT);
-    { const u32x4 ka = *(const u32x4*)(zr + 7 * DG + h * 64 + c4 * 8), kb = *(const u32x4*)(zr + 7 * DG + h * 64 + 32 + c4 * 8);
+    {
       const unsigned kau[4] = {ka.x, ka.y, ka.z, ka.w}, kbu[4] = {kb.x, kb.y, kb.z, kb.w};
       float k1[8], k2[8];
 #pragma unroll
@@ -507,12 +518,11 @@
 #pragma unroll
           for (int i = 0; i < 8; ++i) { KTF[(c4 * 8 + i) * 136 + j] = (bf16)f2bf(k1[i] * df); KTF[(32 + c4 * 8 + i) * 136 + j] = (bf16)f2bf(k2[i] * df);
               KTB[(c4 * 8 + i) * 136 + j] = (bf16)f2bf(k1[i] * db); KTB[(32 + c4 * 8 + i) * 136 + j] = (bf16)f2bf(k2[i] * db); } } }
-    { const u32x4 va = *(const u32x4*)(zr + 8 * DG + h * 64 + c4 * 16), vb = *(const u32x4*)(zr + 8 * DG + h * 64 + c4 * 16 + 8);
+    {
       const unsigned vu[8] = {va.x, va.y, va.z, va.w, vb.x, vb.y, vb.z, vb.w};
 #pragma unroll
       for (int i = 0; i < 8; ++i) { VT[(c4 * 16 + 2 * i) * 136 + j] = (bf16)(vu[i] & 0xffffu); VT[(c4 * 16 + 2 * i + 1) * 136 + j] = (bf16)(vu[i] >> 16); } }
     if (R2) { bf16* QS = (bf16*)(lds + R_QS);
-      const u32x4 qa = *(const u32x4*)(zr + 6 * DG + h * 64 + c4 * 8), qb = *(const u32x4*)(zr + 6 * DG + h * 64 + 32 + c4 * 8);
       const unsigned qau[4] = {qa.x, qa.y, qa.z, qa.w}, qbu[4] = {qb.x, qb.y, qb.z, qb.w};
       float q1[8], q2[8];
 #pragma unroll
@@ -558,20 +568,22 @@
       const float* KVf = (const float*)(p.ws + WS_KV) + ((size_t)((0 * 2 + b) * 8 + h) * 32) * 4096 + tid * 8;
       const float* KVb = (const float*)(p.ws + WS_KV) + ((size_t)((1 * 2 + b) * 8 + h) * 32) * 4096 + tid * 8;
       f32x4 f0 = {0.f, 0.f, 0.f, 0.f}, f1 = f0, g0 = f0, g1 = f0;
-      float cw[4]; cw[0] = 1.f;
-      { const float g2 = gfC * gfC; float c1 = gfC, c2 = g2, c3 = g2 * gfC; const float g4 = g2 * g2; float c0 = 1.f;
-        int m = n - 1;
-        for (; m >= 3; m -= 4) { const f32x4 a0 = *(const f32x4*)(KVf + (size_t)m * 4096), a1 = *(const f32x4*)(KVf + (size_t)m * 4096 + 4), b0 = *(const f32x4*)(KVf + (size_t)(m - 1) * 4096), b1 = *(const f32x4*)(KVf + (size_t)(m - 1) * 4096 + 4),
-              c0v = *(const f32x4*)(KVf + (size_t)(m - 2) * 4096), c1v = *(const f32x4*)(KVf + (size_t)(m - 2) * 4096 + 4), d0v = *(const f32x4*)(KVf + (size_t)(m - 3) * 4096), d1v = *(const f32x4*)(KVf + (size_t)(m - 3) * 4096 + 4);
-            f0 += a0 * c0 + b0 * c1 + c0v * c2 + d0v * c3; f1 += a1 * c0 + b1 * c1 + c1v * c2 + d1v * c3; c0 *= g4; c1 *= g4; c2 *= g4; c3 *= g4; }
+      { float c0 = 1.f; int m = n - 1;
+        for (; m >= 7; m -= 8) { f32x4 xa[8], xb[8];
+#pragma unroll
+            for (int j = 0; j < 8; ++j) { xa[j] = *(const f32x4*)(KVf + (size_t)(m - j) * 4096); xb[j] = *(const f32x4*)(KVf + (size_t)(m - j) * 4096 + 4); }
+            asm volatile("" ::: "memory");
+#pragma unroll
+            for (int j = 0; j < 8; ++j) { f0 += xa[j] * c0; f1 += xb[j] * c0; c0 *= gfC; } }
         for (; m >= 0; --m) { const f32x4 x0 = *(const f32x4*)(KVf + (size_t)m * 4096), x1 = *(const f32x4*)(KVf + (size_t)m * 4096 + 4); f0 += x0 * c0; f1 += x1 * c0; c0 *= gfC; } }
-      { const float g2 = gbC * gbC; float c0 = 1.f, c1 = gbC, c2 = g2, c3 = g2 * gbC; const float g4 = g2 * g2;
-        int m = n + 1;
-        for (; m + 3 < 32; m += 4) { const f32x4 a0 = *(const f32x4*)(KVb + (size_t)m * 4096), a1 = *(const f32x4*)(KVb + (size_t)m * 4096 + 4), b0 = *(const f32x4*)(KVb + (size_t)(m + 1) * 4096), b1 = *(const f32x4*)(KVb + (size_t)(m + 1) * 4096 + 4),
-              c0v = *(const f32x4*)(KVb + (size_t)(m + 2) * 4096), c1v = *(const f32x4*)(KVb + (size_t)(m + 2) * 4096 + 4), d0v = *(const f32x4*)(KVb + (size_t)(m + 3) * 4096), d1v = *(const f32x4*)(KVb + (size_t)(m + 3) * 4096 + 4);
-            g0 += a0 * c0 + b0 * c1 + c0v * c2 + d0v * c3; g1 += a1 * c0 + b1 * c1 + c1v * c2 + d1v * c3; c0 *= g4; c1 *= g4; c2 *= g4; c3 *= g4; }
+      { float c0 = 1.f; int m = n + 1;
+        for (; m + 7 < 32; m += 8) { f32x4 xa[8], xb[8];
+#pragma unroll
+            for (int j = 0; j < 8; ++j) { xa[j] = *(const f32x4*)(KVb + (size_t)(m + j) * 4096); xb[j] = *(const f32x4*)(KVb + (size_t)(m + j) * 4096 + 4); }
+            asm volatile("" ::: "memory");
+#pragma unroll
+            for (int j = 0; j < 8; ++j) { g0 += xa[j] * c0; g1 += xb[j] * c0; c0 *= gbC; } }
         for (; m < 32; ++m) { const f32x4 x0 = *(const f32x4*)(KVb + (size_t)m * 4096), x1 = *(const f32x4*)(KVb + (size_t)m * 4096 + 4); g0 += x0 * c0; g1 += x1 * c0; c0 *= gbC; } }
-      (void)cw;
       const int e = tid >> 3, d0 = (tid & 7) * 8; u32x4 o;
       o.x = pk2(f0[0], f0[1]); o.y = pk2(f0[2], f0[3]); o.z = pk2(f1[0], f1[1]); o.w = pk2(f1[2], f1[3]); *(u32x4*)((bf16*)(lds + R_STF) + e * 72 + d0) = o;
       o.x = pk2(g0[0], g0[1]); o.y = pk2(g0[2], g0[3]); o.z = pk2(g1[0], g1[1]); o.w = pk2(g1[2], g1[3]); *(u32x4*)((bf16*)(lds + R_STB) + e * 72 + d0) = o; }
@@ -624,12 +636,13 @@
     for (int i = tid; i < 930; i += NTHR) BI[i] = p.na_bias[(size_t)(l * 8 + hp * 2) * 465 + i];
     { const int pair = lane & 31, chunk = (lane >> 5) + 2 * (w & 3), hh = w >> 2, h = hp * 2 + hh;
       unsigned* VTd = (unsigned*)(VT + (size_t)hh * 64 * 520);
-#pragma unroll 2
-      for (int a = 0; a < 8; ++a) {
-          const size_t tok = (size_t)b * SEQ + (row_start + a) * 64 + 2 * pair;
-          const bf16* src = Z + tok * DIN + 4 * DG + h * 64 + chunk * 8;
-          const u32x4 x = *(const u32x4*)src, y = *(const u32x4*)(src + DIN);
-          const unsigned xu[4] = {x.x, x.y, x.z, x.w}, yu[4] = {y.x, y.y, y.z, y.w};
+      u32x4 xs[8], ys[8];
+#pragma unroll
+      for (int a = 0; a < 8; ++a) { const size_t tok = (size_t)b * SEQ + (row_start + a) * 64 + 2 * pair;
+          const bf16* src = Z + tok * DIN + 4 * DG + h * 64 + chunk * 8; xs[a] = *(const u32x4*)src; ys[a] = *(const u32x4*)(src + DIN); }
+      asm volatile("" ::: "memory");
+#pragma unroll
+      for (int a = 0; a < 8; ++a) { const unsigned xu[4] = {xs[a].x, xs[a].y, xs[a].z, xs[a].w}, yu[4] = {ys[a].x, ys[a].y, ys[a].z, ys[a].w};
 #pragma unroll
           for (int i = 0; i < 4; ++i) { VTd[(chunk * 8 + 2 * i) * 260 + a * 32 + pair] = (xu[i] & 0xffffu) | (yu[i] << 16);
               VTd[(chunk * 8 + 2 * i + 1) * 260 + a * 32 + pair] = (xu[i] >> 16) | (yu[i] & 0xffff0000u); } } }
@@ -643,18 +656,25 @@
     const float* bi = BI + hh * 465;
     float sc[24][4]; float mx = -1e30f;
 #pragma unroll
-    for (int a = 0; a < 8; ++a)
-#pragma unroll
-        for (int ci = 0; ci < 3; ++ci) { const int kt = a * 3 + ci;
+    for (int hf = 0; hf < 2; ++hf) {
+        bf16x8v kfr[12][2];
+#pragma unroll
+        for (int i = 0; i < 12; ++i) { const int a = 4 * hf + i / 3, ci = i % 3;
             const size_t ktok = (size_t)b * SEQ + (row_start + a) * 64 + 16 * (ct0 + ci) + fr;
+#pragma unroll
+            for (int ks = 0; ks < 2; ++ks) kfr[i][ks] = *(const bf16x8v*)(Z + ktok * DIN + 3 * DG + h * 64 + 32 * ks + 8 * fq); }
+        asm volatile("" ::: "memory");
+#pragma unroll
+        for (int i = 0; i < 12; ++i) { const int a = 4 * hf + i / 3, ci = i % 3, kt = a * 3 + ci;
             f32x4 acc = {0.f, 0.f, 0.f, 0.f};
 #pragma unroll
-            for (int ks = 0; ks < 2; ++ks) { const bf16x8v kf = *(const bf16x8v*)(Z + ktok * DIN + 3 * DG + h * 64 + 32 * ks + 8 * fq); acc = MFMA16(kf, qf[ks], acc); }
+            for (int ks = 0; ks < 2; ++ks) acc = MFMA16(kfr[i][ks], qf[ks], acc);
             const int dr = row_start + a - rq;
 #pragma unroll
             for (int r = 0; r < 4; ++r) { const int kc = 16 * (ct0 + ci) + 4 * fq + r, rel = kc - col_start, dc = kc - c;
                 float v = acc[r] * 0.125f + bi[(dr + 7) * 31 + min(max(dc + 15, 0), 30)];
                 v = (rel >= 0 && rel < 16) ? v : -1e30f; sc[kt][r] = v; mx = fmaxf(mx, v); } }
+    }
     mx = fmaxf(mx, __shfl_xor(mx, 16)); mx = fmaxf(mx, __shfl_xor(mx, 32));
     float sum = 0.f; unsigned pp[24][2];
 #pragma unroll
@@ -681,13 +701,18 @@
     float* us = (float*)lds; float* ys = us + 46 * 512;
     const bf16* Z = (const bf16*)(p.ws + WS_Z);
     const int b = task >> 8, t0 = (task & 255) * 16;
-#pragma unroll
-    for (int it = 0; it < 6; ++it) { const int idx = tid + it * NTHR, tt = idx >> 6, cc = (idx & 63) * 8, tok = t0 - 15 + tt;
-        if (idx < 46 * 64) { f32x4 u0 = {0.f, 0.f, 0.f, 0.f}, u1 = u0;
-            if (tok >= 0 && tok < SEQ) { const bf16* zr = Z + (size_t)(b * SEQ + tok) * DIN; const u32x4 a = *(const u32x4*)(zr + 10 * DG + cc), g = *(const u32x4*)(zr + 11 * DG + cc);
-                u0[0] = bflo(a.x) / (1.f + __expf(-bflo(g.x))); u0[1] = bfhi(a.x) / (1.f + __expf(-bfhi(g.x))); u0[2] = bflo(a.y) / (1.f + __expf(-bflo(g.y))); u0[3] = bfhi(a.y) / (1.f + __expf(-bfhi(g.y)));
-                u1[0] = bflo(a.z) / (1.f + __expf(-bflo(g.z))); u1[1] = bfhi(a.z) / (1.f + __expf(-bfhi(g.z))); u1[2] = bflo(a.w) / (1.f + __expf(-bflo(g.w))); u1[3] = bfhi(a.w) / (1.f + __expf(-bfhi(g.w))); }
-            *(f32x4*)(us + tt * 512 + cc) = u0; *(f32x4*)(us + tt * 512 + cc + 4) = u1; } }
+    { u32x4 av[6], gv[6];
+#pragma unroll
+      for (int it = 0; it < 6; ++it) { const int idx = tid + it * NTHR, tt = idx >> 6, cc = (idx & 63) * 8, tok = t0 - 15 + tt;
+          av[it] = (u32x4){0u, 0u, 0u, 0u}; gv[it] = av[it];
+          if (idx < 46 * 64 && tok >= 0 && tok < SEQ) { const bf16* zr = Z + (size_t)(b * SEQ + tok) * DIN; av[it] = *(const u32x4*)(zr + 10 * DG + cc); gv[it] = *(const u32x4*)(zr + 11 * DG + cc); } }
+      asm volatile("" ::: "memory");
+#pragma unroll
+      for (int it = 0; it < 6; ++it) { const int idx = tid + it * NTHR, tt = idx >> 6, cc = (idx & 63) * 8;
+          if (idx < 46 * 64) { const u32x4 a = av[it], g = gv[it]; f32x4 u0, u1;
+              u0[0] = bflo(a.x) / (1.f + __expf(-bflo(g.x))); u0[1] = bfhi(a.x) / (1.f + __expf(-bfhi(g.x))); u0[2] = bflo(a.y) / (1.f + __expf(-bflo(g.y))); u0[3] = bfhi(a.y) / (1.f + __expf(-bfhi(g.y)));
+              u1[0] = bflo(a.z) / (1.f + __expf(-bflo(g.z))); u1[1] = bfhi(a.z) / (1.f + __expf(-bfhi(g.z))); u1[2] = bflo(a.w) / (1.f + __expf(-bflo(g.w))); u1[3] = bfhi(a.w) / (1.f + __expf(-bfhi(g.w)));
+              *(f32x4*)(us + tt * 512 + cc) = u0; *(f32x4*)(us + tt * 512 + cc + 4) = u1; } } }
     float w[31];
 #pragma unroll
     for (int k = 0; k < 31; ++k) w[k] = p.conv_w[(size_t)(l * 31 + k) * DG + tid];
@@ -716,20 +741,20 @@
     const int G = gridDim.x, bid = obid();
     for (int t = bid; t < 512 * REP_R1; t += G) ret1_task(p, l, t & 511, lds);
     if (G == 256 && REP_NA == 1) {
-        if (bid < 128) na2_task(p, l, bid, lds);
-        else for (int i = 0; i < 3; ++i) na2_task(p, l, 128 + (bid - 128) * 3 + i, lds);
+        if (bid < 128) { for (int i = 0; i < 3; ++i) na2_task(p, l, 128 + bid * 3 + i, lds); }
+        else na2_task(p, l, bid - 128, lds);
     } else for (int t = bid; t < 512 * REP_NA; t += G) na2_task(p, l, t & 511, lds);
     for (int t = bid; t < 512 * REP_CV; t += G) conv_task(p, l, t & 511, lds);
 }
 
 __device__ __forceinline__ void ph_combine(const Params& p_) {
     const Params p = *kparams(); (void)p_;
-    const float* part = (const float*)(p.ws + WS_U); bf16* CAT = (bf16*)(p.ws + WS_CAT); const bf16* Z = (const bf16*)(p.ws + WS_Z);
+    const float* part = (const float*)(p.ws + WS_PART); bf16* CAT = (bf16*)(p.ws + WS_CAT); const bf16* Z = (const bf16*)(p.ws + WS_Z);
     for (int e = obid() * NTHR + otid(); e < MTOK * DG / 4; e += gridDim.x * NTHR) {
         const int row = e >> 7, c4 = (e & 127) * 4, b = row >> 12, k = row & 4095;
         f32x4 s = {0.f, 0.f, 0.f, 0.f};
 #pragma unroll
-        for (int ks = 0; ks < 4; ++ks) s += *(const f32x4*)(part + ((size_t)((b * 4 + ks) * 4096 + k)) * 512 + c4);
+        for (int ks = 0; ks < 2; ++ks) s += *(const f32x4*)(part + ((size_t)((b * 2 + ks) * 4096 + k)) * 512 + c4);
         const u32x2 gz = *(const u32x2*)(Z + (size_t)row * DIN + DG + c4);
         u32x2 w; w.x = pk2(s[0] * silu_f(bflo(gz.x)), s[1] * silu_f(bfhi(gz.x))); w.y = pk2(s[2] * silu_f(bflo(gz.y)), s[3] * silu_f(bfhi(gz.y)));
         *(u32x2*)(CAT + (size_t)row * DM + c4) = w;
@@ -797,7 +822,7 @@
     __syncthreads();
 }
 
-constexpr int NPH = 14;
+constexpr int NPH = 12;
 __global__ void __launch_bounds__(NTHR) mega(Params p) {
     extern __shared__ __attribute__((aligned(16))) unsigned char lds[];
     cg::grid_group grid = cg::this_grid();
@@ -816,7 +841,7 @@
     if (IN(0) && IN(1)) for (int r_ = 1; r_ < REP_SUB; ++r_) xcd_barrier(xb);
 #pragma unroll
     for (int l = 0; l < NL; ++l) {
-        const int pb = 1 + 6 * l;
+        const int pb = 1 + 5 * l;
         const char* Wl = (const char*)(kparams()->ws + WS_WIN + (size_t)l * WROWS * DM * 2);
         if (IN(pb)) {
             if (l == 0) {
@@ -842,27 +867,29 @@
                 EpiZ2 E{Zb, (bf16*)(kparams()->ws + WS_PQT)};
                 pg8::gemm_phase<EpiZ2, SchedZ, true>(ldsl, pg8::Gemm{DM, DM, DM}, S, E);
             }
+            {
+                const int G_ = (int)gridDim.x, b_ = obid(); const bool bal = (G_ == 256);
+                SchedDFT S{(const char*)(kparams()->ws + WS_DFT), (const char*)(kparams()->ws + WS_PQT), bal ? 128 : G_, bal ? b_ - 128 : b_};
+                EpiPart E{(float*)(kparams()->ws + WS_PART)};
+                pg8::gemm_phase<EpiPart, SchedDFT, true>(ldsl, pg8::Gemm{8192, 8192, 4096}, S, E);
+            }
             REPEAT(REP_MIX) ph_mixA(p, l, lds);
         }
         SEAM(pb + 2);
         if (IN(pb + 3)) REPEAT(REP_P3) {
-            { SchedDFT S{(const char*)(kparams()->ws + WS_DFT), (const char*)(kparams()->ws + WS_PQT), (int)gridDim.x, obid()};
-              EpiPart E{(float*)(kparams()->ws + WS_U)};
-              pg8::gemm_phase<EpiPart, SchedDFT, true>(ldsl, pg8::Gemm{8192, 8192, 2048}, S, E); }
             { SchedS S = make_sched(kparams()->ws + WS_CVH, DG, kparams()->ws + WS_WPW + (size_t)l * DG * DG * 2, DG, MTOK, DG);
               EpiGate E{CAT, Zb, 1536, 12 * DG};
               pg8::gemm_phase<EpiGate, SchedS, true>(ldsl, pg8::Gemm{DG, DG, DG}, S, E); }
             for (int t = obid(); t < 512 * REP_R2; t += gridDim.x) ret2_task(p, l, t & 511, lds);
+            ph_combine(p);
         }
         SEAM(pb + 3);
-        if (IN(pb + 4)) REPEAT(REP_CMB) ph_combine(p);
-        SEAM(pb + 4);
-        if (IN(pb + 5)) REPEAT(l == 0 ? REP_OUT : 1) {
+        if (IN(pb + 4)) REPEAT(l == 0 ? REP_OUT : 1) {
             SchedS S = make_sched(CAT, DM, kparams()->ws + WS_WOUT + (size_t)l * DM * DM * 2, DM, MTOK, DM);
             EpiRes E{(l == 0) ? kparams()->x : kparams()->out, kparams()->out, (const float*)(kparams()->ws + WS_MOD) + (size_t)l * 2 * 6144 + 4096};
             pg8::gemm_phase<EpiRes, SchedS, true>(ldsl, pg8::Gemm{DM, DM, DM}, S, E);
         }
-        SEAM(pb + 5);
+        SEAM(pb + 4);
     }
     if (IN(NPH - 1)) ph_final(p);
 #undef IN
```
